# Kernel optimization log

Hardware: AMD Instinct MI355X
Metric: run time of the kernel (lower is better)

The kernel has to match this reference:

```python
"""Two-layer bidirectional hybrid encoder trunk (interleaved token mixers + PEER channel mixer).

Layer i uses token mixer (i mod 2): mixer 0 = short gated convolution (LFM2 style),
mixer 1 = windowed grouped-query attention (+-128 tokens) with per-head sink logit and a
shared T5 relative-position bias. Every layer is followed by a product-key expert
retrieval channel mixer (PEER). Pre-RMSNorm, plain residual adds, final RMSNorm.

Input  x: (BATCH, SEQ, D_MODEL) float32
Output  : (BATCH, SEQ, D_MODEL)
"""
import math
import jax, jax.numpy as jnp
from jax import lax

D_MODEL = 1024
BATCH = 2
SEQ = 8192
DEPTH = 2

N_MIXERS = 2
N_CONV_LAYERS = (DEPTH + N_MIXERS - 1) // N_MIXERS
N_ATTN_LAYERS = DEPTH // N_MIXERS
CONV_WIDTH = 3
N_HEADS = 16
N_KV_HEADS = 4
HEAD_DIM = D_MODEL // N_HEADS
GROUP = N_HEADS // N_KV_HEADS
WINDOW = 128
BLOCK = 128
NEG_INF = -1e30
N_BUCKETS = 32
MAX_DISTANCE = 128
PEER_HEADS = 8
N_KEYS = 128
N_EXPERTS = N_KEYS * N_KEYS
PEER_TOPK = 16
QUERY_DIM = 256
SUB_DIM = QUERY_DIM // 2
PEER_CHUNK = 128
RMS_EPS = 1e-6


def _rmsnorm(x, g):
    xf = x.astype(jnp.float32)
    y = xf * lax.rsqrt(jnp.mean(xf * xf, axis=-1, keepdims=True) + RMS_EPS)
    return (y * g.astype(jnp.float32)).astype(x.dtype)


def _short_conv_mixer(x, w_in, w_conv, w_out):
    gate_b, gate_c, h = jnp.split(x @ w_in, 3, axis=-1)
    y = lax.conv_general_dilated(
        gate_c * h, w_conv[:, None, :].astype(h.dtype),
        window_strides=(1,), padding=((CONV_WIDTH // 2, CONV_WIDTH // 2),),
        dimension_numbers=("NWC", "WIO", "NWC"), feature_group_count=D_MODEL)
    return (gate_b * y) @ w_out


def _t5_bucket(rel):
    half = N_BUCKETS // 2
    max_exact = half // 2
    ret = jnp.where(rel > 0, half, 0)
    n = jnp.abs(rel)
    nf = jnp.maximum(n, 1).astype(jnp.float32)
    large = max_exact + (jnp.log(nf / max_exact) / math.log(MAX_DISTANCE / max_exact)
                         * (half - max_exact)).astype(jnp.int32)
    large = jnp.minimum(large, half - 1)
    return ret + jnp.where(n < max_exact, n, large)


def _windowed_gqa(x, w_qkv, sink, w_o, rel_bias):
    bsz, s, _ = x.shape
    nb = s // BLOCK
    qkv = x @ w_qkv
    q = qkv[..., :N_HEADS * HEAD_DIM].reshape(bsz, nb, BLOCK, N_KV_HEADS, GROUP, HEAD_DIM)
    k = qkv[..., N_HEADS * HEAD_DIM:(N_HEADS + N_KV_HEADS) * HEAD_DIM].reshape(bsz, s, N_KV_HEADS, HEAD_DIM)
    v = qkv[..., (N_HEADS + N_KV_HEADS) * HEAD_DIM:].reshape(bsz, s, N_KV_HEADS, HEAD_DIM)

    def band(t):
        tp = jnp.pad(t, ((0, 0), (BLOCK, BLOCK), (0, 0), (0, 0)))
        tb = tp.reshape(bsz, nb + 2, BLOCK, N_KV_HEADS, HEAD_DIM)
        return jnp.concatenate([tb[:, :-2], tb[:, 1:-1], tb[:, 2:]], axis=2)

    kw, vw = band(k), band(v)
    scores = jnp.einsum("bnqhgd,bnkhd->bnhgqk", q, kw).astype(jnp.float32) / math.sqrt(HEAD_DIM)

    qi = jnp.arange(BLOCK)[:, None]
    kj = jnp.arange(3 * BLOCK)[None, :]
    rel = kj - BLOCK - qi
    bias = rel_bias[_t5_bucket(rel)].astype(jnp.float32)
    bias = jnp.transpose(bias, (2, 0, 1)).reshape(N_KV_HEADS, GROUP, BLOCK, 3 * BLOCK)
    kpos = jnp.arange(nb)[:, None] * BLOCK - BLOCK + jnp.arange(3 * BLOCK)[None, :]
    valid = (jnp.abs(rel) <= WINDOW)[None] & ((kpos >= 0) & (kpos < s))[:, None, :]
    logits = jnp.where(valid[None, :, None, None], scores + bias, NEG_INF)

    sink_logit = jnp.broadcast_to(sink.astype(jnp.float32).reshape(N_KV_HEADS, GROUP, 1, 1),
                                  logits.shape[:-1] + (1,))
    probs = jax.nn.softmax(jnp.concatenate([logits, sink_logit], axis=-1), axis=-1)[..., :-1]
    out = jnp.einsum("bnhgqk,bnkhd->bnqhgd", probs.astype(vw.dtype), vw)
    return out.reshape(bsz, s, N_HEADS * HEAD_DIM) @ w_o


def _peer(xn, w_q, subkeys, u_tab, v_tab):
    bsz, s, d = xn.shape
    t = xn.reshape(-1, d)
    n_tok = t.shape[0]
    q = (t @ w_q).reshape(n_tok, PEER_HEADS, 2, SUB_DIM)
    sc = jnp.einsum("thpd,hpnd->thpn", q, subkeys).astype(jnp.float32)
    sv, si = lax.top_k(sc, PEER_TOPK)
    cand = (sv[:, :, 0, :, None] + sv[:, :, 1, None, :]).reshape(n_tok, PEER_HEADS, PEER_TOPK * PEER_TOPK)
    cidx = (si[:, :, 0, :, None] * N_KEYS + si[:, :, 1, None, :]).reshape(n_tok, PEER_HEADS, PEER_TOPK * PEER_TOPK)
    top_v, pos = lax.top_k(cand, PEER_TOPK)
    idx = jnp.take_along_axis(cidx, pos, axis=-1)
    g = jax.nn.softmax(top_v, axis=-1)

    n_chunks = n_tok // PEER_CHUNK
    n_sel = PEER_HEADS * PEER_TOPK

    def expert_block(args):
        xc, ic, gc = args
        u = jnp.take(u_tab, ic, axis=0)
        h = jnp.einsum("cd,ced->ce", xc, u)
        a = gc.astype(xc.dtype) * jax.nn.gelu(h, approximate=False)
        return jnp.einsum("ce,ced->cd", a, jnp.take(v_tab, ic, axis=0))

    out = lax.map(expert_block, (t.reshape(n_chunks, PEER_CHUNK, d),
                                 idx.reshape(n_chunks, PEER_CHUNK, n_sel),
                                 g.reshape(n_chunks, PEER_CHUNK, n_sel)))
    return out.reshape(bsz, s, d)


def setup_inputs(seed: int = 0) -> dict:
    key = jax.random.key(seed)
    ks = jax.random.split(key, 20)
    D = D_MODEL
    nrm = lambda k, shape, scale: jax.random.normal(k, shape, jnp.float32) * scale
    qkv_cols = (N_HEADS + 2 * N_KV_HEADS) * HEAD_DIM
    return {
        "x": nrm(ks[0], (BATCH, SEQ, D), 1.0),
        "conv_norm_g": 1.0 + nrm(ks[1], (N_CONV_LAYERS, D), 0.02),
        "conv_w_in": nrm(ks[2], (N_CONV_LAYERS, D, 3 * D), D ** -0.5),
        "conv_w": nrm(ks[3], (N_CONV_LAYERS, CONV_WIDTH, D), CONV_WIDTH ** -0.5),
        "conv_w_out": nrm(ks[4], (N_CONV_LAYERS, D, D), D ** -0.5),
        "attn_norm_g": 1.0 + nrm(ks[5], (N_ATTN_LAYERS, D), 0.02),
        "attn_w_qkv": nrm(ks[6], (N_ATTN_LAYERS, D, qkv_cols), D ** -0.5),
        "attn_sink": nrm(ks[7], (N_ATTN_LAYERS, N_HEADS), 0.5),
        "attn_w_o": nrm(ks[8], (N_ATTN_LAYERS, N_HEADS * HEAD_DIM, D), (N_HEADS * HEAD_DIM) ** -0.5),
        "rel_bias": nrm(ks[9], (N_BUCKETS, N_HEADS), 0.1),
        "ffn_norm_g": 1.0 + nrm(ks[10], (DEPTH, D), 0.02),
        "peer_w_q": nrm(ks[11], (DEPTH, D, PEER_HEADS * QUERY_DIM), D ** -0.5),
        "peer_subkeys": nrm(ks[12], (DEPTH, PEER_HEADS, 2, N_KEYS, SUB_DIM), SUB_DIM ** -0.5),
        "peer_u": nrm(ks[13], (DEPTH, N_EXPERTS, D), D ** -0.5),
        "peer_v": nrm(ks[14], (DEPTH, N_EXPERTS, D), D ** -0.5),
        "final_norm_g": 1.0 + nrm(ks[15], (D,), 0.02),
    }


def reference(x, conv_norm_g, conv_w_in, conv_w, conv_w_out, attn_norm_g, attn_w_qkv,
              attn_sink, attn_w_o, rel_bias, ffn_norm_g, peer_w_q, peer_subkeys,
              peer_u, peer_v, final_norm_g):
    for i in range(DEPTH):
        j = i // N_MIXERS
        if i % N_MIXERS == 0:
            x = x + _short_conv_mixer(_rmsnorm(x, conv_norm_g[j]), conv_w_in[j], conv_w[j], conv_w_out[j])
        else:
            x = x + _windowed_gqa(_rmsnorm(x, attn_norm_g[j]), attn_w_qkv[j], attn_sink[j],
                                  attn_w_o[j], rel_bias)
        x = x + _peer(_rmsnorm(x, ffn_norm_g[i]), peer_w_q[i], peer_subkeys[i], peer_u[i], peer_v[i])
    return _rmsnorm(x, final_norm_g)
```

## Files before the change

### kernel.hip

```cpp
#include <hip/hip_runtime.h>
#include <cstdio>
#include <cstdint>
namespace pg8 {
#define PG8_LAS __attribute__((address_space(3)))
typedef unsigned short bf16_t;
typedef short bf16x8 __attribute__((ext_vector_type(8)));
typedef float f32x4 __attribute__((ext_vector_type(4)));
typedef unsigned u32x4 __attribute__((ext_vector_type(4)));
constexpr int BM = 256, BK = 64, HALF = 128, HTB = HALF * BK * 2  , STAGE_BYTES = 8 * HTB, NXCD = 8, WGM = 8;

__host__ __device__ __forceinline__ int lds_byte(int r, int c) { const int st = (r >> 4) * 2 + (c >> 5), rr = r & 15, cc = c & 31, ob = rr * 64 + cc * 2; return st * 1024 + (ob ^ (((ob >> 9) & 1) << 5)); }
__host__ __device__ __forceinline__ void stage_rc(int b, int& R, int& C) { const int st = b / 1024, sb = b % 1024, swz = sb ^ (((sb >> 9) & 1) << 5); R = (st >> 1) * 16 + swz / 64; C = (st & 1) * 32 + (swz % 64) / 2; }
__host__ __device__ __forceinline__ int perm32(int rho) { const int n = rho >> 4, i = rho & 15; return 8 * (i >> 2) + 4 * n + (i & 3); }

struct Unit { int pm, pn; };
struct Gemm { const bf16_t* A; const bf16_t* Bt; int M, N, K; };

struct StaticOrder {
    int nM, nN, nwg, G, c;
    __host__ __device__ void init(int M, int N, int G_, int c_) { nM = M / BM; nN = N / BM; nwg = nM * nN; G = G_; c = c_; }
    __host__ __device__ bool next(int i, Unit& u) const {
        const long L = (long)i * G + c; if (L >= nwg) return false;
        int wgid = (int)L; { const int q = nwg / NXCD, r = nwg % NXCD, xcd = wgid % NXCD, off = wgid / NXCD; wgid = (xcd < r ? xcd * (q + 1) : r * (q + 1) + (xcd - r) * q) + off; }
        const int nig = WGM * nN, gid = wgid / nig, fm = gid * WGM, gsz = (nM - fm) < WGM ? (nM - fm) : WGM;
        u.pm = fm + ((wgid % nig) % gsz); u.pn = (wgid % nig) / gsz; return true;
    }
    __device__ __forceinline__ void a_ready(const Unit&) const {}
    __device__ __forceinline__ void done(const Unit&) const {}
};

__device__ __forceinline__ unsigned cvt_pk_bf16(float lo, float hi) { unsigned r; asm volatile("v_cvt_pk_bf16_f32 %0, %1, %2" : "=v"(r) : "v"(lo), "v"(hi)); return r; }
typedef unsigned u32x2 __attribute__((ext_vector_type(2)));
__device__ __forceinline__ float row_rstd(const float* ss, int row) {
    const f32x4* p = (const f32x4*)(ss + (size_t)row * 16);
    const f32x4 a = p[0], b = p[1], c = p[2], d = p[3];
    const float s = (((a[0] + a[1]) + (a[2] + a[3])) + ((b[0] + b[1]) + (b[2] + b[3]))) + (((c[0] + c[1]) + (c[2] + c[3])) + ((d[0] + d[1]) + (d[2] + d[3])));
    return __builtin_amdgcn_rsqf(s * (1.0f / 1024.0f) + 1e-6f);
}
struct EpiBf16RS {
    static constexpr bool PERM = true, AFTER_DRAIN = false;
    bf16_t* O0; int ld0; int nt0; bf16_t* O1; bf16_t* O2; int ld1; const float* ss;
    __device__ __forceinline__ void operator()(const f32x4 (&acc)[2][2][4][2], const Unit& u, int wr, int wc, int fr, int fq) const {
        bf16_t* base; int ld, colt;
        if (u.pn < nt0) { base = O0; ld = ld0; colt = u.pn * BM; } else if (u.pn == nt0) { base = O1; ld = ld1; colt = 0; } else { base = O2; ld = ld1; colt = (u.pn - nt0 - 1) * BM; }
        const int row0 = u.pm * BM + wr * 64 + fr, col0 = colt + wc * 32 + 8 * fq;
#pragma unroll
        for (int ai = 0; ai < 2; ++ai)
#pragma unroll
            for (int m = 0; m < 4; ++m) { const int row = row0 + ai * HALF + m * 16; const float rs = row_rstd(ss, row); bf16_t* rowp = base + (size_t)row * ld + col0;
#pragma unroll
                for (int bj = 0; bj < 2; ++bj) { const f32x4 v0 = acc[ai][bj][m][0] * rs, v1 = acc[ai][bj][m][1] * rs;
                    u32x4 w; w.x = cvt_pk_bf16(v0[0], v0[1]); w.y = cvt_pk_bf16(v0[2], v0[3]); w.z = cvt_pk_bf16(v1[0], v1[1]); w.w = cvt_pk_bf16(v1[2], v1[3]);
                    *(u32x4*)(rowp + bj * HALF) = w; } }
    }
};
struct EpiResid {
    static constexpr bool PERM = false, AFTER_DRAIN = false;
    const float* base; float* out; bf16_t* xb; float* ss;
    __device__ __forceinline__ void operator()(const f32x4 (&acc)[2][2][4][2], const Unit& u, int wr, int wc, int fr, int fq) const {
        const int row0 = u.pm * BM + wr * 64 + fr, col0 = u.pn * BM + wc * 32 + 4 * fq;
#pragma unroll
        for (int ai = 0; ai < 2; ++ai)
#pragma unroll
            for (int m = 0; m < 4; ++m) { const int row = row0 + ai * HALF + m * 16; float sq = 0.f;
#pragma unroll
                for (int bj = 0; bj < 2; ++bj)
#pragma unroll
                    for (int n = 0; n < 2; ++n) { const size_t off = (size_t)row * 1024 + col0 + bj * HALF + n * 16;
                        const f32x4 o = *(const f32x4*)(base + off) + acc[ai][bj][m][n];
                        *(f32x4*)(out + off) = o; sq += (o[0] * o[0] + o[1] * o[1]) + (o[2] * o[2] + o[3] * o[3]);
                        u32x2 w; w.x = cvt_pk_bf16(o[0], o[1]); w.y = cvt_pk_bf16(o[2], o[3]); *(u32x2*)(xb + off) = w; }
                sq += __shfl_xor(sq, 16); sq += __shfl_xor(sq, 32);
                if (fq == 0) ss[(size_t)row * 16 + u.pn * 4 + wc] = sq; }
    }
};

template <class Epi, class Sched, bool ALIGN_EPI = false, bool SP2 = false>
__device__ __forceinline__ void gemm_phase(PG8_LAS unsigned char* lds, const Gemm g, const Sched& S, const Epi& E) {
    const int tid = threadIdx.x, wid = __builtin_amdgcn_readfirstlane(tid >> 6), lane = tid & 63, wr = wid >> 2, wc = wid & 3, fr = lane & 15, fq = lane >> 4;
    const int K = g.K, nt = K / BK;
    unsigned voffA[2], voffB[2];
#pragma unroll
    for (int i = 0; i < 2; ++i) { int R, C; stage_rc(tid * 16 + i * 8192, R, C); const int Rb = Epi::PERM ? ((R & ~31) + perm32(R & 31)) : R;
        voffA[i] = (unsigned)(R * K + C) * 2u; voffB[i] = (unsigned)(Rb * K + C) * 2u; }
    const size_t kstep = (size_t)(BK * 2);
    const size_t hstep = (size_t)HALF * K * 2;
    const size_t tstep = 2 * hstep;
    const unsigned ldsw = (unsigned)wid * 1024u;
    const int aoff = lds_byte(wr * 64 + fr, fq * 8), boff = lds_byte(wc * 32 + fr, fq * 8);
#define PG8_SA(b, h) (((b) * 2 + (h)) * HTB)
#define PG8_SB(b, h) ((4 + (b) * 2 + (h)) * HTB)
#define PG8_STAGE(bufoff, gbase, voff) do { _Pragma("unroll") for (int _i = 0; _i < 2; ++_i) \
        __builtin_amdgcn_global_load_lds((const unsigned*)((const char*)(gbase) + (voff)[_i]), (PG8_LAS unsigned*)(lds + (bufoff) + ldsw + _i * 8192), 16, 0, 0); } while (0)
#define PG8_LDA(dst, b, h) do { _Pragma("unroll") for (int m = 0; m < 4; ++m) _Pragma("unroll") for (int k = 0; k < 2; ++k) dst[m][k] = *(const PG8_LAS bf16x8*)(lds + PG8_SA(b, h) + aoff + m * 2048 + k * 1024); } while (0)
#define PG8_LDB(dst, b, h) do { _Pragma("unroll") for (int n = 0; n < 2; ++n) _Pragma("unroll") for (int k = 0; k < 2; ++k) dst[n][k] = *(const PG8_LAS bf16x8*)(lds + PG8_SB(b, h) + boff + n * 2048 + k * 1024); } while (0)
#define PG8_MMA(ai, bj, At, Bt) do { __builtin_amdgcn_s_setprio(1); _Pragma("unroll") for (int m = 0; m < 4; ++m) _Pragma("unroll") for (int n = 0; n < 2; ++n) _Pragma("unroll") for (int k = 0; k < 2; ++k) \
        acc[ai][bj][m][n] = __builtin_amdgcn_mfma_f32_16x16x32_bf16(Bt[n][k], At[m][k], acc[ai][bj][m][n], 0, 0, 0); __builtin_amdgcn_s_setprio(0); } while (0)
#define PG8_WAIT_V(n) asm volatile("s_waitcnt vmcnt(" #n ")" ::: "memory")
#define PG8_WAIT_L(n) asm volatile("s_waitcnt lgkmcnt(" #n ")" ::: "memory")
#define PG8_BAR __builtin_amdgcn_s_barrier()
#define PG8_SCHED __builtin_amdgcn_sched_barrier(0)
    Unit cur, nxt; int ui = 0;
    if (!S.next(0, cur)) return;
    f32x4 acc[2][2][4][2];
#pragma unroll
    for (int a = 0; a < 2; ++a)
#pragma unroll
        for (int b = 0; b < 2; ++b)
#pragma unroll
            for (int m = 0; m < 4; ++m)
#pragma unroll
                for (int n = 0; n < 2; ++n) acc[a][b][m][n] = (f32x4){0.f, 0.f, 0.f, 0.f};
    bf16x8 At[4][2], B0[2][2], B1[2][2];
    const char* cA = (const char*)g.A + (size_t)cur.pm * tstep; const char* cB = (const char*)g.Bt + (size_t)cur.pn * tstep;
    S.a_ready(cur);
    if constexpr (SP2) {
        PG8_STAGE(PG8_SB(0, 0), cB, voffB); PG8_STAGE(PG8_SB(0, 1), cB + hstep, voffB); PG8_STAGE(PG8_SA(0, 0), cA, voffA); PG8_STAGE(PG8_SA(0, 1), cA + hstep, voffA);
        if (wr == 1) PG8_BAR;
        PG8_WAIT_V(2); PG8_BAR;
        PG8_STAGE(PG8_SB(1, 0), cB + kstep, voffB); PG8_STAGE(PG8_SA(1, 0), cA + kstep, voffA); PG8_STAGE(PG8_SB(1, 1), cB + hstep + kstep, voffB);
        PG8_WAIT_V(6); PG8_BAR;
    } else {
        PG8_STAGE(PG8_SB(0, 0), cB, voffB); PG8_STAGE(PG8_SA(0, 0), cA, voffA); PG8_STAGE(PG8_SB(0, 1), cB + hstep, voffB); PG8_STAGE(PG8_SA(0, 1), cA + hstep, voffA);
        if (wr == 1) PG8_BAR;
        PG8_WAIT_V(4); PG8_BAR;
        PG8_STAGE(PG8_SB(1, 0), cB + kstep, voffB); PG8_STAGE(PG8_SA(1, 0), cA + kstep, voffA); PG8_STAGE(PG8_SB(1, 1), cB + hstep + kstep, voffB);
        PG8_WAIT_V(6); PG8_BAR;
    }
    for (;;) {
        const bool has_next = S.next(ui + 1, nxt);
        const char* nA = has_next ? (const char*)g.A + (size_t)nxt.pm * tstep : cA; const char* nB = has_next ? (const char*)g.Bt + (size_t)nxt.pn * tstep : cB;
        for (int t = 0; t < nt; t += 2) {
            const bool last = (t == nt - 2);
            const char* a1 = cA + (size_t)(t + 1) * kstep;
            const char* a2 = last ? nA : cA + (size_t)(t + 2) * kstep; const char* b2 = last ? nB : cB + (size_t)(t + 2) * kstep;
            const char* a3 = a2 + kstep; const char* b3 = b2 + kstep;
            if (last && has_next) S.a_ready(nxt);
            if constexpr (SP2) {
            PG8_LDB(B0, 0, 0); PG8_LDB(B1, 0, 1); PG8_SCHED; PG8_LDA(At, 0, 0); PG8_STAGE(PG8_SA(1, 1), a1 + hstep, voffA);
            PG8_WAIT_V(8); PG8_WAIT_L(0); PG8_BAR; PG8_MMA(0, 0, At, B0); PG8_MMA(0, 1, At, B1); PG8_BAR; PG8_SCHED;
            PG8_LDA(At, 0, 1); PG8_STAGE(PG8_SB(0, 0), b2, voffB); PG8_STAGE(PG8_SB(0, 1), b2 + hstep, voffB); PG8_STAGE(PG8_SA(0, 0), a2, voffA);
            PG8_WAIT_V(8); PG8_WAIT_L(0); PG8_BAR; PG8_MMA(1, 0, At, B0); PG8_MMA(1, 1, At, B1); PG8_BAR; PG8_SCHED;
            PG8_LDB(B0, 1, 0); PG8_LDB(B1, 1, 1); PG8_SCHED; PG8_LDA(At, 1, 0); PG8_STAGE(PG8_SA(0, 1), a2 + hstep, voffA);
            PG8_WAIT_V(8); PG8_WAIT_L(0); PG8_BAR; PG8_MMA(0, 0, At, B0); PG8_MMA(0, 1, At, B1); PG8_BAR; PG8_SCHED;
            PG8_LDA(At, 1, 1); PG8_STAGE(PG8_SB(1, 0), b3, voffB); PG8_STAGE(PG8_SB(1, 1), b3 + hstep, voffB); PG8_STAGE(PG8_SA(1, 0), a3, voffA);
            PG8_WAIT_V(8); PG8_WAIT_L(0); PG8_BAR; PG8_MMA(1, 0, At, B0); PG8_MMA(1, 1, At, B1); PG8_BAR; PG8_SCHED;
            } else {
            PG8_LDB(B0, 0, 0); PG8_SCHED; PG8_LDA(At, 0, 0); PG8_STAGE(PG8_SA(1, 1), a1 + hstep, voffA);
            PG8_WAIT_L(8); PG8_BAR; PG8_WAIT_L(0); PG8_MMA(0, 0, At, B0); PG8_BAR; PG8_SCHED;
            PG8_LDB(B1, 0, 1); PG8_STAGE(PG8_SB(0, 0), b2, voffB);
            PG8_BAR; PG8_WAIT_L(0); PG8_MMA(0, 1, At, B1); PG8_BAR;
            PG8_LDA(At, 0, 1); PG8_STAGE(PG8_SA(0, 0), a2, voffA);
            PG8_BAR; PG8_WAIT_L(0); PG8_MMA(1, 0, At, B0); PG8_BAR; PG8_SCHED;
            PG8_STAGE(PG8_SB(0, 1), b2 + hstep, voffB);
            PG8_WAIT_V(6); PG8_BAR; PG8_MMA(1, 1, At, B1); PG8_BAR;
            PG8_LDB(B0, 1, 0); PG8_SCHED; PG8_LDA(At, 1, 0); PG8_STAGE(PG8_SA(0, 1), a2 + hstep, voffA);
            PG8_WAIT_L(8); PG8_BAR; PG8_WAIT_L(0); PG8_MMA(0, 0, At, B0); PG8_BAR; PG8_SCHED;
            PG8_LDB(B1, 1, 1); PG8_STAGE(PG8_SB(1, 0), b3, voffB);
            PG8_BAR; PG8_WAIT_L(0); PG8_MMA(0, 1, At, B1); PG8_BAR;
            PG8_LDA(At, 1, 1); PG8_STAGE(PG8_SA(1, 0), a3, voffA);
            PG8_BAR; PG8_WAIT_L(0); PG8_MMA(1, 0, At, B0); PG8_BAR; PG8_SCHED;
            PG8_STAGE(PG8_SB(1, 1), b3 + hstep, voffB);
            PG8_WAIT_V(6); PG8_BAR; PG8_MMA(1, 1, At, B1); PG8_BAR;
            }
        }
        if constexpr (ALIGN_EPI) { if (wr == 0) PG8_BAR; }
        if constexpr (!Epi::AFTER_DRAIN) { E(acc, cur, wr, wc, fr, fq); S.done(cur); }
        if (!has_next) break;
#pragma unroll
        for (int a = 0; a < 2; ++a)
#pragma unroll
            for (int b = 0; b < 2; ++b)
#pragma unroll
                for (int m = 0; m < 4; ++m)
#pragma unroll
                    for (int n = 0; n < 2; ++n) acc[a][b][m][n] = (f32x4){0.f, 0.f, 0.f, 0.f};
        cur = nxt; cA = nA; cB = nB; ++ui;
        if constexpr (ALIGN_EPI) { if (wr == 1) PG8_BAR; }
    }
    PG8_WAIT_V(0);
    if constexpr (!ALIGN_EPI) { if (wr == 0) PG8_BAR; }
    PG8_BAR;
    if constexpr (Epi::AFTER_DRAIN) { E.fused(acc, cur, wr, wc, fr, fq, lds, wid, lane); S.done(cur); }
#undef PG8_SA
#undef PG8_SB
#undef PG8_STAGE
#undef PG8_LDA
#undef PG8_LDB
#undef PG8_MMA
#undef PG8_WAIT_V
#undef PG8_WAIT_L
#undef PG8_BAR
#undef PG8_SCHED
}
}

constexpr int NWAVES = 8;
constexpr int BATCH = 2, SEQ = 8192, D = 1024, T = BATCH * SEQ;
constexpr int NIN = 3072, NQKV = 1536, NPQ = 2048, NEXP = 16384;
constexpr float LOG2E = 1.4426950408889634f;
constexpr float QSCALE = 0.125f * LOG2E;
constexpr float NEGBIG = -1e30f;
#ifndef MK_PER_PHASE
#define MK_PER_PHASE 0
#endif
constexpr int NPH = 18;
#ifndef REP_MASK
#define REP_MASK 0
#endif
#define REPS(k) for (int rep_ = 0; rep_ < (((REP_MASK) >> (k)) & 1) + 1; ++rep_)

constexpr size_t MiB = 1u << 20;
constexpr size_t WS_CTL = 0, CTL_ZERO_BYTES = 65536;
constexpr size_t WS_WIN = 1 * MiB, WS_WOUT = 7 * MiB, WS_WQKV = 9 * MiB, WS_WO = 12 * MiB, WS_WPQ = 14 * MiB, WS_SK = 22 * MiB;
constexpr size_t WS_SS = 23 * MiB;
constexpr size_t WS_IDX = 28 * MiB, WS_GATE = 36 * MiB, WS_XB = 44 * MiB, WS_Y = 76 * MiB, WS_U = 108 * MiB, WS_V = 172 * MiB;
constexpr size_t WS_G1 = 236 * MiB, WS_PQ = 332 * MiB, WS_Q = 396 * MiB, WS_K = 428 * MiB, WS_VV = 436 * MiB, WS_AO = 444 * MiB, WS_END = 476 * MiB;
constexpr size_t WS_HP = WS_G1, WS_A = WS_G1 + 64 * MiB;
constexpr int CW_BAR = 4096;
constexpr int CW_WQ = 8192;

constexpr int RING_BYTES = 131072;
constexpr int LDSCTL_OFF = RING_BYTES, MISC_OFF = LDSCTL_OFF + 320;
constexpr int LDS_BYTES = 147456;

#define LAS __attribute__((address_space(3)))
typedef unsigned short bf16;
typedef unsigned v4u __attribute__((ext_vector_type(4)));
typedef unsigned v2u __attribute__((ext_vector_type(2)));
typedef float f32x4 __attribute__((ext_vector_type(4)));
typedef float f32x2 __attribute__((ext_vector_type(2)));
typedef float f32x16 __attribute__((ext_vector_type(16)));
typedef short bf16x8 __attribute__((ext_vector_type(8)));
typedef __bf16 bf16x2_t __attribute__((ext_vector_type(2)));
#define LDS_WAIT() asm volatile("s_waitcnt lgkmcnt(0)" ::: "memory")
#define DI __device__ __forceinline__

DI unsigned pk2(float lo, float hi) { f32x2 v = {lo, hi}; bf16x2_t b = __builtin_convertvector(v, bf16x2_t); return __builtin_bit_cast(unsigned, b); }
DI float bf_lo(unsigned u) { return __uint_as_float(u << 16); }
DI float bf_hi(unsigned u) { return __uint_as_float(u & 0xffff0000u); }
DI float wave_sum(float v) {
#pragma unroll
    for (int o = 1; o < 64; o <<= 1) v += __shfl_xor(v, o);
    return v;
}
#define XB_TMO      128
#define XB_XCNT(j)  (256  + 64 * (j))
#define XB_XSUB(j)  (1280 + 64 * (j))
#define XB_XGEN(j)  (2304 + 64 * (j))
#define XB_TOP      3328
#define XB_TOPGEN   3392
#define XCD_BAR_WORDS 3456
#define XB_SPIN_CAP (1u << 18)

__device__ __forceinline__ unsigned xb_ld(unsigned* p)              { return __hip_atomic_load(p, __ATOMIC_RELAXED, __HIP_MEMORY_SCOPE_AGENT); }
__device__ __forceinline__ unsigned xb_add(unsigned* p, unsigned v) { return __hip_atomic_fetch_add(p, v, __ATOMIC_RELAXED, __HIP_MEMORY_SCOPE_AGENT); }
__device__ __forceinline__ unsigned xb_xcc_id() { return (unsigned)__builtin_amdgcn_s_getreg((3 << 11) | 20) & 0xFu; }
#define XB_SPIN(cond, bar) do { unsigned _sp = 0; while (cond) { __builtin_amdgcn_s_sleep(1); \
    if ((++_sp & 255u) == 0u) { if (xb_ld(&(bar)[XB_TMO])) break; if (_sp > XB_SPIN_CAP) { atomicAdd(&(bar)[XB_TMO], 1u); break; } } } } while (0)

struct XcdBarrier {
    unsigned* bar; unsigned x;
    volatile LAS unsigned* st;
};

__device__ __forceinline__ XcdBarrier xcd_barrier_post(unsigned* bar, volatile LAS unsigned* st) {
    XcdBarrier b; b.bar = bar; b.x = xb_xcc_id(); b.st = st;
    if (threadIdx.x == 0) (void)xb_add(&bar[XB_XCNT(b.x)], 1u);
    return b;
}
__device__ __forceinline__ void xcd_barrier_complete(unsigned* bar, unsigned x, unsigned& nloc, unsigned& nx) {
    const unsigned G = gridDim.x * gridDim.y * gridDim.z;
    unsigned sum, cnt, mine, sp = 0u;
    for (;;) {
        sum = 0u; cnt = 0u; mine = 0u;
#pragma unroll
        for (unsigned j = 0; j < 16; ++j) { const unsigned c = xb_ld(&bar[XB_XCNT(j)]); sum += c; cnt += (c > 0u) ? 1u : 0u; mine = (j == x) ? c : mine; }
        if (sum == G) break;
        __builtin_amdgcn_s_sleep(1);
        if ((++sp & 255u) == 0u) { if (xb_ld(&bar[XB_TMO])) break; if (sp > XB_SPIN_CAP) { atomicAdd(&bar[XB_TMO], 1u); break; } }
    }
    nloc = mine > 0u ? mine : 1u; nx = cnt > 0u ? cnt : 1u;
}

__device__ __forceinline__ void xcd_barrier(const XcdBarrier& b) {
    asm volatile("s_waitcnt vmcnt(0)" ::: "memory");
    __syncthreads();
    if (threadIdx.x == 0) {
        unsigned* bar = b.bar;
        __builtin_amdgcn_s_waitcnt(0);
        unsigned nloc = b.st[0], nx = b.st[1];
        if (nloc == 0u) { xcd_barrier_complete(bar, b.x, nloc, nx); b.st[0] = nloc; b.st[1] = nx; }
        const unsigned old = xb_add(&bar[XB_XSUB(b.x)], 1u);
        const unsigned gen = old / nloc;
        if (old + 1u == (gen + 1u) * nloc) {
            __builtin_amdgcn_fence(__ATOMIC_RELEASE, "agent");
            asm volatile("s_waitcnt vmcnt(0)" ::: "memory");
            const unsigned og = xb_add(&bar[XB_TOP], 1u);
            const unsigned tg = og / nx;
            if (og + 1u == (tg + 1u) * nx) xb_add(&bar[XB_TOPGEN], 1u);
            else XB_SPIN(xb_ld(&bar[XB_TOPGEN]) == tg, bar);
            __builtin_amdgcn_fence(__ATOMIC_ACQUIRE, "agent");
            xb_add(&bar[XB_XGEN(b.x)], 1u);
            asm volatile("s_waitcnt vmcnt(0)" ::: "memory");
        } else {
            XB_SPIN(xb_ld(&bar[XB_XGEN(b.x)]) == gen, bar);
            __builtin_amdgcn_fence(__ATOMIC_ACQUIRE, "agent");
            asm volatile("s_waitcnt vmcnt(0)" ::: "memory");
        }
    }
    __syncthreads();
}

DI void p0_transpose_item(const float* W, int K, int N, bf16* WT, LAS float* scr, int item, int lane, const float* gain, int nscaled, float cscale) {
    const int nblk = N / 32, kb = item / nblk, nb = item % nblk, k0 = 64 * kb, n0 = 32 * nb;
    float tv[32];
#pragma unroll
    for (int i = 0; i < 32; ++i) tv[i] = W[(size_t)(k0 + 2 * i + (lane >> 5)) * N + n0 + (lane & 31)];
#pragma unroll
    for (int i = 0; i < 32; ++i) { const int kk = 2 * i + (lane >> 5); float v = tv[i]; if (gain) v *= gain[k0 + kk]; scr[kk * 33 + (lane & 31)] = v; }
    LDS_WAIT();
    const int c = lane & 7;
#pragma unroll
    for (int j = 0; j < 4; ++j) { const int n = (lane >> 3) + 8 * j; const LAS float* s = scr + (8 * c) * 33 + n; const float cs = (n0 + n < nscaled) ? cscale : 1.f;
        v4u o; o.x = pk2(s[0 * 33] * cs, s[1 * 33] * cs); o.y = pk2(s[2 * 33] * cs, s[3 * 33] * cs); o.z = pk2(s[4 * 33] * cs, s[5 * 33] * cs); o.w = pk2(s[6 * 33] * cs, s[7 * 33] * cs);
        *(v4u*)(WT + (size_t)(n0 + n) * K + k0 + 8 * c) = o; }
    LDS_WAIT();
}
struct P0Args { const float *x, *conv_g, *w_in, *w_out, *attn_g, *w_qkv, *w_o, *ffn_g, *w_pq, *subk, *pu, *pv;
                bf16 *WinT, *WoutT, *WqkvT, *WoT, *WpqT, *SKb; unsigned char *U8, *V8; bf16* XB; float* SS0; };
DI void p0_prologue(const P0Args& a, LAS unsigned char* lds, int vcu, int G, int wave, int lane, int tid) {
    LAS float* scr = (LAS float*)(lds + wave * 16384);
    const int gw = vcu * NWAVES + wave, NGW = G * NWAVES;
    constexpr int I_IN = 16 * (NIN / 32), I_OUT = 16 * (D / 32), I_QKV = 16 * (NQKV / 32), I_O = I_OUT, I_PQ = 16 * (NPQ / 32);
    constexpr int NITEMS = I_IN + I_OUT + I_QKV + I_O + 2 * I_PQ;
    for (int it = gw; it < NITEMS; it += NGW) {
        int r = it;
        if (r < I_IN) { p0_transpose_item(a.w_in, D, NIN, a.WinT, scr, r, lane, a.conv_g, 0, 1.f); continue; } r -= I_IN;
        if (r < I_OUT) { p0_transpose_item(a.w_out, D, D, a.WoutT, scr, r, lane, nullptr, 0, 1.f); continue; } r -= I_OUT;
        if (r < I_QKV) { p0_transpose_item(a.w_qkv, D, NQKV, a.WqkvT, scr, r, lane, a.attn_g, 1024, QSCALE); continue; } r -= I_QKV;
        if (r < I_O) { p0_transpose_item(a.w_o, D, D, a.WoT, scr, r, lane, nullptr, 0, 1.f); continue; } r -= I_O;
        if (r < I_PQ) { p0_transpose_item(a.w_pq, D, NPQ, a.WpqT, scr, r, lane, a.ffn_g, 0, 1.f); continue; } r -= I_PQ;
        p0_transpose_item(a.w_pq + (size_t)D * NPQ, D, NPQ, a.WpqT + (size_t)NPQ * D, scr, r, lane, a.ffn_g + D, 0, 1.f);
    }
    const size_t gt = (size_t)vcu * (NWAVES * 64) + tid, NGT = (size_t)G * NWAVES * 64;
    constexpr size_t C_SK = (size_t)2 * 8 * 2 * 128 * 128 / 8;
    for (size_t c = gt; c < C_SK; c += NGT) { const f32x4 v0 = *(const f32x4*)(a.subk + c * 8), v1 = *(const f32x4*)(a.subk + c * 8 + 4);
        v4u o; o.x = pk2(v0[0], v0[1]); o.y = pk2(v0[2], v0[3]); o.z = pk2(v1[0], v1[1]); o.w = pk2(v1[2], v1[3]); *(v4u*)(a.SKb + c * 8) = o; }
    { const size_t gwv = (size_t)gw, NB = (size_t)2 * NEXP * D / 2048;
      for (size_t blk = gwv; blk < 2 * NB; blk += (size_t)NGW) { const bool isv = blk >= NB; const size_t bb = isv ? blk - NB : blk; const int layer = (int)(bb / (NB / 2));
        const float* src = (isv ? a.pv : a.pu) + bb * 2048; unsigned char* dst = (isv ? a.V8 : a.U8) + bb * 2048;
        f32x4 v[8];
#pragma unroll
        for (int j = 0; j < 8; ++j) v[j] = __builtin_nontemporal_load((const f32x4*)(src + 256 * j) + lane);
#pragma unroll
        for (int j = 0; j < 8; ++j) { unsigned w;
            if (isv) { const f32x4 t = v[j] * 1024.0f; int wi = __builtin_amdgcn_cvt_pk_fp8_f32(t[0], t[1], 0, false); wi = __builtin_amdgcn_cvt_pk_fp8_f32(t[2], t[3], wi, true); w = (unsigned)wi; }
            else { const f32x4 g = *((const f32x4*)(a.ffn_g + layer * D + 256 * (j & 3)) + lane); const f32x4 t = v[j] * g * 512.0f; w = 0u;
#pragma unroll
                for (int e = 0; e < 4; ++e) { const int qi = (int)__builtin_rintf(fminf(fmaxf(t[e], -127.f), 127.f)); w |= ((unsigned)qi & 0xffu) << (8 * e); } }
            *((unsigned*)(dst + 256 * j) + lane) = w; } } }
    for (int m0 = 2 * gw; m0 < T; m0 += 2 * NGW) {
        f32x4 v[2][4]; float s2[2];
#pragma unroll
        for (int r = 0; r < 2; ++r)
#pragma unroll
            for (int j = 0; j < 4; ++j) v[r][j] = *((const f32x4*)(a.x + (size_t)(m0 + r) * D) + lane + 64 * j);
#pragma unroll
        for (int r = 0; r < 2; ++r) { float s = 0.f;
#pragma unroll
            for (int j = 0; j < 4; ++j) s += (v[r][j][0] * v[r][j][0] + v[r][j][1] * v[r][j][1]) + (v[r][j][2] * v[r][j][2] + v[r][j][3] * v[r][j][3]);
            s2[r] = wave_sum(s); }
#pragma unroll
        for (int r = 0; r < 2; ++r) { const int m = m0 + r;
            v2u* o8 = (v2u*)(a.XB + (size_t)m * D) + lane;
#pragma unroll
            for (int j = 0; j < 4; ++j) { v2u w; w.x = pk2(v[r][j][0], v[r][j][1]); w.y = pk2(v[r][j][2], v[r][j][3]); o8[64 * j] = w; }
            if (lane < 4) { f32x4 z = {0.f, 0.f, 0.f, 0.f}; ((f32x4*)(a.SS0 + (size_t)(2 * T + m) * 16))[lane] = z; ((f32x4*)(a.SS0 + (size_t)(4 * T + m) * 16))[lane] = z;
                if (lane == 0) z[0] = s2[r]; ((f32x4*)(a.SS0 + (size_t)m * 16))[lane] = z; } }
    }
}

DI void conv_gate_phase(const bf16* G1, const float* cw, bf16* Y, int vcu, int G, int tid) {
    const size_t gt = (size_t)vcu * (NWAVES * 64) + tid, NGT = (size_t)G * NWAVES * 64;
    for (size_t c = gt; c < (size_t)T * (D / 8); c += NGT) {
        const int t = (int)(c / (D / 8)), d0 = (int)(c % (D / 8)) * 8, ts = t % SEQ;
        const v4u gb = *(const v4u*)(G1 + (size_t)t * NIN + d0);
        float acc[8];
#pragma unroll
        for (int i = 0; i < 8; ++i) acc[i] = 0.f;
#pragma unroll
        for (int w = 0; w < 3; ++w) { const int tt = ts + w - 1;
            if (tt >= 0 && tt < SEQ) {
                const v4u gc = *(const v4u*)(G1 + (size_t)(t + w - 1) * NIN + D + d0), hh = *(const v4u*)(G1 + (size_t)(t + w - 1) * NIN + 2 * D + d0);
                const f32x4 w0 = *(const f32x4*)(cw + w * D + d0), w1 = *(const f32x4*)(cw + w * D + d0 + 4);
                acc[0] += w0[0] * (bf_lo(gc.x) * bf_lo(hh.x)); acc[1] += w0[1] * (bf_hi(gc.x) * bf_hi(hh.x));
                acc[2] += w0[2] * (bf_lo(gc.y) * bf_lo(hh.y)); acc[3] += w0[3] * (bf_hi(gc.y) * bf_hi(hh.y));
                acc[4] += w1[0] * (bf_lo(gc.z) * bf_lo(hh.z)); acc[5] += w1[1] * (bf_hi(gc.z) * bf_hi(hh.z));
                acc[6] += w1[2] * (bf_lo(gc.w) * bf_lo(hh.w)); acc[7] += w1[3] * (bf_hi(gc.w) * bf_hi(hh.w)); } }
        v4u o; o.x = pk2(acc[0] * bf_lo(gb.x), acc[1] * bf_hi(gb.x)); o.y = pk2(acc[2] * bf_lo(gb.y), acc[3] * bf_hi(gb.y));
        o.z = pk2(acc[4] * bf_lo(gb.z), acc[5] * bf_hi(gb.z)); o.w = pk2(acc[6] * bf_lo(gb.w), acc[7] * bf_hi(gb.w));
        *(v4u*)(Y + (size_t)t * D + d0) = o;
    }
}

template <int CTRL> DI unsigned dppu(unsigned v) { return (unsigned)__builtin_amdgcn_update_dpp(0, (int)v, CTRL, 0xf, 0xf, false); }
DI unsigned umax(unsigned a, unsigned b) { return a > b ? a : b; }
DI unsigned umin(unsigned a, unsigned b) { return a < b ? a : b; }
DI unsigned rowmax_u(unsigned v) { v = umax(v, dppu<0x128>(v)); v = umax(v, dppu<0x124>(v)); v = umax(v, dppu<0x122>(v)); v = umax(v, dppu<0x121>(v)); return v; }
DI float rowsum_f(float v) { v += __uint_as_float(dppu<0x128>(__float_as_uint(v))); v += __uint_as_float(dppu<0x124>(__float_as_uint(v))); v += __uint_as_float(dppu<0x122>(__float_as_uint(v))); v += __uint_as_float(dppu<0x121>(__float_as_uint(v))); return v; }
DI unsigned f2key(float f) { const unsigned u = __float_as_uint(f); return u ^ ((unsigned)((int)u >> 31) | 0x80000000u); }
DI float key2f(unsigned k) { const unsigned u = (k & 0x80000000u) ? (k ^ 0x80000000u) : ~k; return __uint_as_float(u); }
DI unsigned cand_ij(int c) {
    unsigned i, j;
    if (c < 16) { i = 0; j = c; } else if (c < 24) { i = 1; j = c - 16; } else if (c < 29) { i = 2; j = c - 24; } else if (c < 33) { i = 3; j = c - 29; }
    else if (c < 36) { i = 4; j = c - 33; } else if (c < 38) { i = 5; j = c - 36; } else if (c < 40) { i = 6; j = c - 38; } else if (c < 42) { i = 7; j = c - 40; }
    else { i = 8 + (c - 42); j = 0; }
    return (i & 15u) | (j << 4);
}
#define CE_DESC(a, b) do { const unsigned _hi = umax(a, b), _lo = umin(a, b); a = _hi; b = _lo; } while (0)
DI void route_phase(const bf16* PQ, const bf16* SK, unsigned short* IDX, float* GATE, LAS unsigned char* lds, int vcu, int G, int wave, int lane, int tid) {
    const int fr = lane & 15, fq = lane >> 4;
    LAS unsigned char* TAB = lds;
    LAS unsigned char* SKL = lds + 256;
    if (tid < 64) TAB[tid] = (unsigned char)(tid < 50 ? cand_ij(tid) : 0xff);
    LAS unsigned* gcnt = (LAS unsigned*)(lds + 128);
    constexpr int NITEM = (T / 128) * 8;
    for (int item0 = vcu; item0 < NITEM; ) {
        const int h = item0 & 7; int nrun = 0;
        for (int it = item0; it < NITEM && (it & 7) == h; it += G) ++nrun;
        __syncthreads();
        for (int c = tid; c < 2 * 128 * 16; c += NWAVES * 64) { const int row = c >> 4, c16 = c & 15;
            *(LAS v4u*)(SKL + row * 272 + c16 * 16) = *(const v4u*)(SK + (size_t)(h * 256 + row) * 128 + c16 * 8); }
        if (tid == 0) *gcnt = 0u;
        __syncthreads();
      for (;;) {
        unsigned grp = 0u; if (lane == 0) grp = __hip_atomic_fetch_add(gcnt, 1u, __ATOMIC_RELAXED, __HIP_MEMORY_SCOPE_WORKGROUP);
        grp = (unsigned)__builtin_amdgcn_readfirstlane((int)grp);
        if (grp >= (unsigned)(nrun * 8)) break;
        const int tile = (item0 + (int)(grp >> 3) * G) >> 3, t0 = tile * 128 + (int)(grp & 7u) * 16;
        unsigned res[2][4];
#pragma unroll
        for (int p = 0; p < 2; ++p) {
            bf16x8 af[4];
#pragma unroll
            for (int ks = 0; ks < 4; ++ks) af[ks] = *(const bf16x8*)(PQ + (size_t)(t0 + fr) * NPQ + h * 256 + p * 128 + ks * 32 + fq * 8);
            f32x4 acc[8];
#pragma unroll
            for (int n = 0; n < 8; ++n) { acc[n] = (f32x4){0.f, 0.f, 0.f, 0.f};
#pragma unroll
                for (int ks = 0; ks < 4; ++ks) { const bf16x8 bfr = *(const LAS bf16x8*)(SKL + (p * 128 + n * 16 + fr) * 272 + ks * 64 + fq * 16);
                    acc[n] = __builtin_amdgcn_mfma_f32_16x16x32_bf16(af[ks], bfr, acc[n], 0, 0, 0); } }
            unsigned L[4][8];
#pragma unroll
            for (int r = 0; r < 4; ++r)
#pragma unroll
                for (int n = 0; n < 8; ++n) L[r][n] = (f2key(acc[n][r]) & ~127u) | (unsigned)(127 - (16 * n + fr));
#define CE4(i, j) do { _Pragma("unroll") for (int r = 0; r < 4; ++r) CE_DESC(L[r][i], L[r][j]); } while (0)
            CE4(0, 1); CE4(2, 3); CE4(4, 5); CE4(6, 7);
            CE4(0, 2); CE4(1, 3); CE4(4, 6); CE4(5, 7);
            CE4(1, 2); CE4(5, 6); CE4(0, 4); CE4(3, 7);
            CE4(1, 5); CE4(2, 6);
            CE4(1, 4); CE4(3, 6);
            CE4(2, 4); CE4(3, 5);
            CE4(3, 4);
#undef CE4
            unsigned rr[4] = {0u, 0u, 0u, 0u};
#pragma unroll
            for (int k = 0; k < 16; ++k) {
                unsigned gm[4];
#pragma unroll
                for (int r = 0; r < 4; ++r) gm[r] = umax(L[r][0], dppu<0x128>(L[r][0]));
#pragma unroll
                for (int r = 0; r < 4; ++r) gm[r] = umax(gm[r], dppu<0x124>(gm[r]));
#pragma unroll
                for (int r = 0; r < 4; ++r) gm[r] = umax(gm[r], dppu<0x122>(gm[r]));
#pragma unroll
                for (int r = 0; r < 4; ++r) gm[r] = umax(gm[r], dppu<0x121>(gm[r]));
#pragma unroll
                for (int r = 0; r < 4; ++r) { rr[r] = (fr == k) ? gm[r] : rr[r]; const bool pop = (L[r][0] == gm[r]);
#pragma unroll
                    for (int n = 0; n < 7; ++n) L[r][n] = pop ? L[r][n + 1] : L[r][n];
                    L[r][7] = pop ? 0u : L[r][7]; }
            }
#pragma unroll
            for (int r = 0; r < 4; ++r) res[p][r] = rr[r];
        }
        const int gbase = (lane & 48) * 4;
        unsigned ck[4][4];
#pragma unroll
        for (int r = 0; r < 4; ++r)
#pragma unroll
            for (int s = 0; s < 4; ++s) { const int c = fr + 16 * s; const unsigned tb = TAB[c & 63];
                const unsigned k0 = (unsigned)__builtin_amdgcn_ds_bpermute(gbase + (int)(tb & 15u) * 4, (int)res[0][r]);
                const unsigned k1 = (unsigned)__builtin_amdgcn_ds_bpermute(gbase + (int)((tb >> 4) & 15u) * 4, (int)res[1][r]);
                const float v = key2f((k0 & ~127u) | 64u) + key2f((k1 & ~127u) | 64u);
                ck[r][s] = (c < 50) ? ((f2key(v) & ~63u) | (unsigned)(63 - c)) : 0u; }
        unsigned sel[4] = {0u, 0u, 0u, 0u};
#pragma unroll
        for (int k = 0; k < 16; ++k) {
            unsigned gm[4];
#pragma unroll
            for (int r = 0; r < 4; ++r) { const unsigned lm = umax(umax(ck[r][0], ck[r][1]), umax(ck[r][2], ck[r][3])); gm[r] = umax(lm, dppu<0x128>(lm)); }
#pragma unroll
            for (int r = 0; r < 4; ++r) gm[r] = umax(gm[r], dppu<0x124>(gm[r]));
#pragma unroll
            for (int r = 0; r < 4; ++r) gm[r] = umax(gm[r], dppu<0x122>(gm[r]));
#pragma unroll
            for (int r = 0; r < 4; ++r) gm[r] = umax(gm[r], dppu<0x121>(gm[r]));
#pragma unroll
            for (int r = 0; r < 4; ++r) { sel[r] = (fr == k) ? gm[r] : sel[r];
#pragma unroll
                for (int s = 0; s < 4; ++s) ck[r][s] = (ck[r][s] == gm[r]) ? 0u : ck[r][s]; }
        }
#pragma unroll
        for (int r = 0; r < 4; ++r) {
            const int t = t0 + 4 * fq + r;
            const int cs = 63 - (int)(sel[r] & 63u); const unsigned tb = TAB[cs & 63];
            const unsigned k0 = (unsigned)__builtin_amdgcn_ds_bpermute(gbase + (int)(tb & 15u) * 4, (int)res[0][r]);
            const unsigned k1 = (unsigned)__builtin_amdgcn_ds_bpermute(gbase + (int)((tb >> 4) & 15u) * 4, (int)res[1][r]);
            const int e = (127 - (int)(k0 & 127u)) * 128 + (127 - (int)(k1 & 127u));
            const float val = key2f((sel[r] & ~63u) | 32u), top = key2f((rowmax_u(sel[r]) & ~63u) | 32u);
            const float ex = __builtin_amdgcn_exp2f((val - top) * LOG2E), sum = rowsum_f(ex);
            IDX[(size_t)t * 128 + h * 16 + fr] = (unsigned short)e; GATE[(size_t)t * 128 + h * 16 + fr] = ex / sum;
        }
      }
        item0 += nrun * G;
    }
}

DI float dot8(v4u x, v4u u, float acc) {
    acc += bf_lo(x.x) * bf_lo(u.x); acc += bf_hi(x.x) * bf_hi(u.x); acc += bf_lo(x.y) * bf_lo(u.y); acc += bf_hi(x.y) * bf_hi(u.y);
    acc += bf_lo(x.z) * bf_lo(u.z); acc += bf_hi(x.z) * bf_hi(u.z); acc += bf_lo(x.w) * bf_lo(u.w); acc += bf_hi(x.w) * bf_hi(u.w);
    return acc;
}
DI void fma8(float* acc, float a, v4u v) {
    acc[0] += a * bf_lo(v.x); acc[1] += a * bf_hi(v.x); acc[2] += a * bf_lo(v.y); acc[3] += a * bf_hi(v.y);
    acc[4] += a * bf_lo(v.z); acc[5] += a * bf_hi(v.z); acc[6] += a * bf_lo(v.w); acc[7] += a * bf_hi(v.w);
}
DI f32x2 fp8lo(unsigned w) { return __builtin_amdgcn_cvt_pk_f32_fp8((int)w, false); }
DI f32x2 fp8hi(unsigned w) { return __builtin_amdgcn_cvt_pk_f32_fp8((int)w, true); }

template <int CTRL> DI float dppf(float v) { return __uint_as_float(dppu<CTRL>(__float_as_uint(v))); }
struct UTok { v4u xa, xb; v4u uw[16]; };
DI void u_issue(UTok& S, const unsigned char* U8s, const unsigned short* IDX, const bf16* XB, int t, int s, int lane) {
    const int g = lane >> 3, k = lane & 7;
    const int i0 = IDX[(size_t)t * 128 + lane], i1 = IDX[(size_t)t * 128 + 64 + lane];
    const v4u* xr = (const v4u*)(XB + (size_t)t * D + 128 * s + 16 * k);
    S.xa = xr[0]; S.xb = xr[1];
#pragma unroll
    for (int i = 0; i < 16; ++i) { const unsigned idx = (unsigned)__builtin_amdgcn_ds_bpermute((8 * (i & 7) + g) * 4, i < 8 ? i0 : i1);
        S.uw[i] = *(const v4u*)(U8s + (idx * 1024u + 16u * (unsigned)k)); }
}
DI void u_compute(const UTok& S, float* HPs, int t, int lane) {
    const int g = lane >> 3, k = lane & 7;
    const v4u xa = S.xa, xb = S.xb;
    float xv[16];
    xv[0] = bf_lo(xa.x); xv[1] = bf_hi(xa.x); xv[2] = bf_lo(xa.y); xv[3] = bf_hi(xa.y); xv[4] = bf_lo(xa.z); xv[5] = bf_hi(xa.z); xv[6] = bf_lo(xa.w); xv[7] = bf_hi(xa.w);
    xv[8] = bf_lo(xb.x); xv[9] = bf_hi(xb.x); xv[10] = bf_lo(xb.y); xv[11] = bf_hi(xb.y); xv[12] = bf_lo(xb.z); xv[13] = bf_hi(xb.z); xv[14] = bf_lo(xb.w); xv[15] = bf_hi(xb.w);
    float am = 0.f;
#pragma unroll
    for (int i = 0; i < 16; ++i) am = fmaxf(am, __builtin_fabsf(xv[i]));
    am = fmaxf(am, dppf<0xB1>(am)); am = fmaxf(am, dppf<0x4E>(am)); am = fmaxf(am, dppf<0x141>(am));
    am = fmaxf(am, 1e-20f);
    const float qs = 127.0f / am, dq = am * (1.0f / (127.0f * 512.0f));
    unsigned xq[4];
#pragma unroll
    for (int q = 0; q < 4; ++q) { unsigned w = 0u;
#pragma unroll
        for (int e = 0; e < 4; ++e) { const int qi = (int)__builtin_rintf(xv[4 * q + e] * qs); w |= ((unsigned)qi & 0xffu) << (8 * e); }
        xq[q] = w; }
    int p[16];
#pragma unroll
    for (int i = 0; i < 16; ++i) { int a0 = __builtin_amdgcn_sdot4((int)xq[0], (int)S.uw[i][0], 0, false), a1 = __builtin_amdgcn_sdot4((int)xq[1], (int)S.uw[i][1], 0, false);
        a0 = __builtin_amdgcn_sdot4((int)xq[2], (int)S.uw[i][2], a0, false); a1 = __builtin_amdgcn_sdot4((int)xq[3], (int)S.uw[i][3], a1, false);
        p[i] = a0 + a1; }
    const bool h4 = k >= 4, h1 = k & 1, h2 = k & 2;
    int q8[8], q4[4], q2[2];
#pragma unroll
    for (int j = 0; j < 8; ++j) { const int keep = h4 ? p[8 + j] : p[j], send = h4 ? p[j] : p[8 + j]; q8[j] = keep + (int)dppu<0x141>((unsigned)send); }
#pragma unroll
    for (int j = 0; j < 4; ++j) { const int keep = h1 ? q8[4 + j] : q8[j], send = h1 ? q8[j] : q8[4 + j]; q4[j] = keep + (int)dppu<0xB1>((unsigned)send); }
#pragma unroll
    for (int j = 0; j < 2; ++j) { const int keep = h2 ? q4[2 + j] : q4[j], send = h2 ? q4[j] : q4[2 + j]; q2[j] = keep + (int)dppu<0x4E>((unsigned)send); }
    const int ib = (h4 ? 8 : 0) + (h1 ? 4 : 0) + (h2 ? 2 : 0);
    HPs[(size_t)t * 128 + 8 * ib + g] = (float)q2[0] * dq; HPs[(size_t)t * 128 + 8 * ib + 8 + g] = (float)q2[1] * dq;
}
struct VTok { v4u vw[16]; float av[16]; };
DI void v_issue(VTok& S, const unsigned char* V8s, const unsigned short* IDX, const float* A, int t, int lane) {
    const int g = lane >> 3, k = lane & 7;
    const int i0 = IDX[(size_t)t * 128 + lane], i1 = IDX[(size_t)t * 128 + 64 + lane];
    const float a0 = A[(size_t)t * 128 + lane], a1 = A[(size_t)t * 128 + 64 + lane];
#pragma unroll
    for (int i = 0; i < 16; ++i) { const int ad = (8 * (i & 7) + g) * 4; const int idx = __builtin_amdgcn_ds_bpermute(ad, i < 8 ? i0 : i1);
        S.av[i] = __uint_as_float((unsigned)__builtin_amdgcn_ds_bpermute(ad, (int)__float_as_uint(i < 8 ? a0 : a1)));
        S.vw[i] = *(const v4u*)(V8s + ((unsigned)idx * 1024u + 16u * (unsigned)k)); }
}
template <bool FINAL>
DI void v_compute(const VTok& S, float* xf, bf16* XB, float* ss_out, int t, int s, int lane) {
    const int k = lane & 7;
    const bool b3 = lane & 8, b4 = lane & 16, b5 = lane & 32;
    const int col = 128 * s + 16 * k + (b3 ? 8 : 0) + (b4 ? 4 : 0) + (b5 ? 2 : 0);
    float* xo = xf + (size_t)t * D + col;
    f32x2 o = *(const f32x2*)xo;
    f32x2 acc[8];
#pragma unroll
    for (int i = 0; i < 8; ++i) acc[i] = (f32x2){0.f, 0.f};
#pragma unroll
    for (int i = 0; i < 16; ++i) { const f32x2 a2 = {S.av[i], S.av[i]};
#pragma unroll
        for (int q = 0; q < 4; ++q) { acc[2 * q] = __builtin_elementwise_fma(a2, fp8lo(S.vw[i][q]), acc[2 * q]); acc[2 * q + 1] = __builtin_elementwise_fma(a2, fp8hi(S.vw[i][q]), acc[2 * q + 1]); } }
    float v[16];
#pragma unroll
    for (int i = 0; i < 8; ++i) { v[2 * i] = acc[i].x; v[2 * i + 1] = acc[i].y; }
    float v8[8], v4[4], v2[2];
#pragma unroll
    for (int j = 0; j < 8; ++j) { const float keep = b3 ? v[8 + j] : v[j], send = b3 ? v[j] : v[8 + j]; v8[j] = keep + __shfl_xor(send, 8); }
#pragma unroll
    for (int j = 0; j < 4; ++j) { const float keep = b4 ? v8[4 + j] : v8[j], send = b4 ? v8[j] : v8[4 + j]; v4[j] = keep + __shfl_xor(send, 16); }
#pragma unroll
    for (int j = 0; j < 2; ++j) { const float keep = b5 ? v4[2 + j] : v4[j], send = b5 ? v4[j] : v4[2 + j]; v2[j] = keep + __shfl_xor(send, 32); }
    o.x += v2[0]; o.y += v2[1];
    *(f32x2*)xo = o;
    if (!FINAL) *(unsigned*)(XB + (size_t)t * D + col) = pk2(o.x, o.y);
    const float sq = wave_sum(o.x * o.x + o.y * o.y);
    if (lane == 0) ss_out[(size_t)t * 16 + s] = sq;
}
constexpr int XG = 8, XNG = T / XG;
DI unsigned wave_ticket(unsigned* head, int lane) {
    unsigned v = 0u; if (lane == 0) v = __hip_atomic_fetch_add(head, 1u, __ATOMIC_RELAXED, __HIP_MEMORY_SCOPE_AGENT);
    return (unsigned)__builtin_amdgcn_readfirstlane((int)v);
}
template <int PASS, bool FINAL>
DI void sliced_pass(const unsigned char* TAB, const unsigned short* IDX, const bf16* XBc, bf16* XBw, float* HP, const float* A, float* xf, float* ss_out,
                    unsigned* heads, unsigned* census, volatile LAS unsigned* slot, int wave, int lane, int tid) {
    const int own = (int)(xb_xcc_id() & 7u);
    __syncthreads();
    if (tid == 0) { unsigned all = 1u;
#pragma unroll 1
        for (int q = 0; q < 8; ++q) { const unsigned n = xb_ld(census + XB_XCNT(q)) + xb_ld(census + XB_XCNT(q + 8)); all &= (n > 0u) ? 1u : 0u; }
        slot[1] = all; }
    __syncthreads();
    const int nds = slot[1] ? 1 : 8;
#pragma unroll 1
    for (int ds = 0; ds < nds; ++ds) { const int s = (own + ds) & 7;
        unsigned* head = heads + 64 * s; const unsigned char* Ts = TAB + 128 * s;
        unsigned tk = wave_ticket(head, lane);
        if (tk >= (unsigned)XNG) continue;
        int t0 = (int)tk * XG;
        if (PASS == 0) { float* HPs = HP + (size_t)s * T * 128;
            UTok P, Q; u_issue(P, Ts, IDX, XBc, t0, s, lane);
            for (;;) { const unsigned nxt = wave_ticket(head, lane); int nt0 = 0;
#pragma unroll 1
                for (int j = 0; j < XG; j += 2) { u_issue(Q, Ts, IDX, XBc, t0 + j + 1, s, lane); u_compute(P, HPs, t0 + j, lane);
                    if (j + 2 < XG) u_issue(P, Ts, IDX, XBc, t0 + j + 2, s, lane); else { nt0 = (int)nxt * XG; if (nxt < (unsigned)XNG) u_issue(P, Ts, IDX, XBc, nt0, s, lane); }
                    u_compute(Q, HPs, t0 + j + 1, lane); }
                if (nxt >= (unsigned)XNG) break; t0 = nt0; }
        } else {
            VTok P, Q; v_issue(P, Ts, IDX, A, t0, lane);
            for (;;) { const unsigned nxt = wave_ticket(head, lane); int nt0 = 0;
#pragma unroll 1
                for (int j = 0; j < XG; j += 2) { v_issue(Q, Ts, IDX, A, t0 + j + 1, lane); v_compute<FINAL>(P, xf, XBw, ss_out, t0 + j, s, lane);
                    if (j + 2 < XG) v_issue(P, Ts, IDX, A, t0 + j + 2, lane); else { nt0 = (int)nxt * XG; if (nxt < (unsigned)XNG) v_issue(P, Ts, IDX, A, nt0, lane); }
                    v_compute<FINAL>(Q, xf, XBw, ss_out, t0 + j + 1, s, lane); }
                if (nxt >= (unsigned)XNG) break; t0 = nt0; }
        } }
}
DI void reduce_phase(const float* HP, const float* GATE, const float* ss_in, float* A, int vcu, int G, int tid) {
    const size_t gt = (size_t)vcu * (NWAVES * 64) + tid, NGT = (size_t)G * NWAVES * 64;
    for (size_t c = gt; c < (size_t)T * 128; c += NGT) { float h = 0.f;
#pragma unroll
        for (int s = 0; s < 8; ++s) h += HP[(size_t)s * T * 128 + c];
        h *= pg8::row_rstd(ss_in, (int)(c >> 7));
        A[c] = (1.0f / 1024.0f) * GATE[c] * (0.5f * h * (1.f + erff(h * 0.70710678118654752f))); }
}
DI void final_phase(const float* ss, float* xf, const float* fin_g, int vcu, int G, int wave, int lane) {
    for (int m = vcu * NWAVES + wave; m < T; m += G * NWAVES) { const float rf = pg8::row_rstd(ss, m);
        f32x4* xr = (f32x4*)(xf + (size_t)m * D) + lane;
#pragma unroll
        for (int j = 0; j < 4; ++j) xr[64 * j] = xr[64 * j] * rf * *((const f32x4*)fin_g + lane + 64 * j); }
}

DI int t5_bucket(int rel) {
    const int n = rel < 0 ? -rel : rel; int b;
    if (n < 8) b = n; else if (n < 12) b = 8; else if (n < 16) b = 9; else if (n < 23) b = 10; else if (n < 32) b = 11; else if (n < 46) b = 12; else if (n < 64) b = 13; else if (n < 91) b = 14; else b = 15;
    return b + (rel > 0 ? 16 : 0);
}
DI int crow(int reg, int h) { return (reg & 3) + 8 * (reg >> 2) + 4 * h; }
constexpr int AT_KL = 0, AT_KSTR = 144, AT_VT = 384 * AT_KSTR  , AT_VSTR = 776, AT_BT = AT_VT + 64 * AT_VSTR  , AT_END = AT_BT + 4 * 512 * 4;
static_assert(AT_END <= RING_BYTES, "attention LDS");
DI void attn_phase(const bf16* Qg, const bf16* Kg, const bf16* Vg, bf16* AO, const float* rel_bias, const float* sink, LAS unsigned char* lds, int vcu, int G, int wave, int lane, int tid) {
    const int r = lane & 31, h = lane >> 5;
    for (int unit = vcu; unit < BATCH * 4 * (SEQ / 128); unit += G) {
        const int b = unit / 256, kvh = (unit % 256) / 64, blk = unit % 64;
        __syncthreads();
        for (int c = tid; c < 384 * 8; c += NWAVES * 64) { const int row = c >> 3, c8 = c & 7, ts = blk * 128 - 128 + row;
            v4u kv = {0u, 0u, 0u, 0u}, vv = {0u, 0u, 0u, 0u};
            if (ts >= 0 && ts < SEQ) { const size_t g = (size_t)(b * SEQ + ts) * 256 + kvh * 64 + c8 * 8; kv = *(const v4u*)(Kg + g); vv = *(const v4u*)(Vg + g); }
            *(LAS v4u*)(lds + AT_KL + row * AT_KSTR + c8 * 16) = kv;
            LAS unsigned short* vt = (LAS unsigned short*)(lds + AT_VT) + (c8 * 8) * (AT_VSTR / 2) + row;
            vt[0 * (AT_VSTR / 2)] = (unsigned short)(vv.x & 0xffffu); vt[1 * (AT_VSTR / 2)] = (unsigned short)(vv.x >> 16);
            vt[2 * (AT_VSTR / 2)] = (unsigned short)(vv.y & 0xffffu); vt[3 * (AT_VSTR / 2)] = (unsigned short)(vv.y >> 16);
            vt[4 * (AT_VSTR / 2)] = (unsigned short)(vv.z & 0xffffu); vt[5 * (AT_VSTR / 2)] = (unsigned short)(vv.z >> 16);
            vt[6 * (AT_VSTR / 2)] = (unsigned short)(vv.w & 0xffffu); vt[7 * (AT_VSTR / 2)] = (unsigned short)(vv.w >> 16); }
        for (int c = tid; c < 4 * 512; c += NWAVES * 64) { const int g = c >> 9, i = c & 511, rel = i - 255;
            float v = NEGBIG; if (rel >= -128 && rel <= 128) v = rel_bias[t5_bucket(rel) * 16 + kvh * 4 + g] * LOG2E;
            *(LAS float*)(lds + AT_BT + c * 4) = v; }
        __syncthreads();
        const int g = wave >> 1, qh = wave & 1, head = kvh * 4 + g;
        const float sinkl = sink[head] * LOG2E;
        bf16x8 qf[2][4];
#pragma unroll
        for (int qt = 0; qt < 2; ++qt)
#pragma unroll
            for (int s = 0; s < 4; ++s) qf[qt][s] = *(const bf16x8*)(Qg + (size_t)(b * SEQ + blk * 128 + qh * 64 + qt * 32 + r) * D + head * 64 + s * 16 + h * 8);
        float m[2] = {sinkl, sinkl}, l[2] = {0.f, 0.f};
        f32x16 o[2][2];
#pragma unroll
        for (int qt = 0; qt < 2; ++qt)
#pragma unroll
            for (int dt = 0; dt < 2; ++dt)
#pragma unroll
                for (int i = 0; i < 16; ++i) o[qt][dt][i] = 0.f;
        int kt_lo = 2 * qh, kt_hi = 2 * qh + 9;
        if (blk == 0 && kt_lo < 4) kt_lo = 4;
        if (blk == SEQ / 128 - 1 && kt_hi > 7) kt_hi = 7;
#pragma unroll 1
        for (int kt = kt_lo; kt <= kt_hi; ++kt) {
            bf16x8 kf[4];
#pragma unroll
            for (int s = 0; s < 4; ++s) kf[s] = *(const LAS bf16x8*)(lds + AT_KL + (32 * kt + r) * AT_KSTR + s * 32 + h * 16);
            bf16x8 vf[2][2];
#pragma unroll
            for (int dt = 0; dt < 2; ++dt)
#pragma unroll
                for (int s2 = 0; s2 < 2; ++s2) { const LAS unsigned char* vp = lds + AT_VT + (32 * dt + r) * AT_VSTR + (32 * kt + 16 * s2 + 4 * h) * 2;
                    const v2u lo = *(const LAS v2u*)vp, hi2 = *(const LAS v2u*)(vp + 16); v4u w = {lo.x, lo.y, hi2.x, hi2.y}; vf[dt][s2] = __builtin_bit_cast(bf16x8, w); }
#pragma unroll
            for (int qt = 0; qt < 2; ++qt) {
                f32x16 s;
                const LAS float* bt = (const LAS float*)(lds + AT_BT) + g * 512 + 127 + 32 * kt + 4 * h - (64 * qh + 32 * qt + r);
#pragma unroll
                for (int i = 0; i < 16; ++i) s[i] = bt[(i & 3) + 8 * (i >> 2)];
#pragma unroll
                for (int k4 = 0; k4 < 4; ++k4) s = __builtin_amdgcn_mfma_f32_32x32x16_bf16(kf[k4], qf[qt][k4], s, 0, 0, 0);
                float mx = s[0];
#pragma unroll
                for (int i = 1; i < 16; ++i) mx = fmaxf(mx, s[i]);
                mx = fmaxf(mx, __shfl_xor(mx, 32));
                const float mn = fmaxf(m[qt], mx), al = __builtin_amdgcn_exp2f(m[qt] - mn); m[qt] = mn;
                float ps = 0.f;
#pragma unroll
                for (int i = 0; i < 16; ++i) { s[i] = __builtin_amdgcn_exp2f(s[i] - mn); ps += s[i]; }
                l[qt] = l[qt] * al + ps;
#pragma unroll
                for (int dt = 0; dt < 2; ++dt)
#pragma unroll
                    for (int i = 0; i < 16; ++i) o[qt][dt][i] *= al;
                bf16x8 pf[2];
#pragma unroll
                for (int s2 = 0; s2 < 2; ++s2) { v4u w; w.x = pk2(s[8 * s2 + 0], s[8 * s2 + 1]); w.y = pk2(s[8 * s2 + 2], s[8 * s2 + 3]); w.z = pk2(s[8 * s2 + 4], s[8 * s2 + 5]); w.w = pk2(s[8 * s2 + 6], s[8 * s2 + 7]); pf[s2] = __builtin_bit_cast(bf16x8, w); }
#pragma unroll
                for (int dt = 0; dt < 2; ++dt)
#pragma unroll
                    for (int s2 = 0; s2 < 2; ++s2) o[qt][dt] = __builtin_amdgcn_mfma_f32_32x32x16_bf16(vf[dt][s2], pf[s2], o[qt][dt], 0, 0, 0);
            }
        }
#pragma unroll
        for (int qt = 0; qt < 2; ++qt) {
            const float lt = l[qt] + __shfl_xor(l[qt], 32) + __builtin_amdgcn_exp2f(sinkl - m[qt]), inv = 1.0f / lt;
            bf16* op = AO + (size_t)(b * SEQ + blk * 128 + qh * 64 + qt * 32 + r) * D + head * 64 + 4 * h;
#pragma unroll
            for (int dt = 0; dt < 2; ++dt)
#pragma unroll
                for (int gq = 0; gq < 4; ++gq) { v2u w; w.x = pk2(o[qt][dt][4 * gq] * inv, o[qt][dt][4 * gq + 1] * inv); w.y = pk2(o[qt][dt][4 * gq + 2] * inv, o[qt][dt][4 * gq + 3] * inv);
                    *(v2u*)(op + 32 * dt + 8 * gq) = w; }
        }
    }
}

struct Args { const float* in[16]; float* out; unsigned char* ws; int ph_lo, ph_hi; };
__global__ void __launch_bounds__(NWAVES * 64, 2) fwd_kernel(Args args) {
    extern __shared__ __attribute__((aligned(16))) unsigned char lds_raw[];
    LAS unsigned char* lds = (LAS unsigned char*)lds_raw;
    volatile LAS unsigned* MISC = (volatile LAS unsigned*)(lds + MISC_OFF);
    const int tid = threadIdx.x, lane = tid & 63, wave = __builtin_amdgcn_readfirstlane(tid >> 6);
    const int G = gridDim.x; const int bx = blockIdx.x; const int vcu = (G % 8 == 0) ? (bx % 8) * (G / 8) + bx / 8 : bx;
    unsigned char* ws = args.ws;
    unsigned* ctl = (unsigned*)(ws + WS_CTL);
    const float* x = args.in[0]; const float* conv_g = args.in[1]; const float* w_in = args.in[2]; const float* conv_w = args.in[3]; const float* w_out = args.in[4];
    const float* attn_g = args.in[5]; const float* w_qkv = args.in[6]; const float* sink = args.in[7]; const float* w_o = args.in[8]; const float* rel_bias = args.in[9];
    const float* ffn_g = args.in[10]; const float* w_pq = args.in[11]; const float* subk = args.in[12]; const float* pu = args.in[13]; const float* pv = args.in[14]; const float* fin_g = args.in[15];
    float* out = args.out;
    bf16* WinT = (bf16*)(ws + WS_WIN); bf16* WoutT = (bf16*)(ws + WS_WOUT); bf16* WqkvT = (bf16*)(ws + WS_WQKV); bf16* WoT = (bf16*)(ws + WS_WO); bf16* WpqT = (bf16*)(ws + WS_WPQ); bf16* SKb = (bf16*)(ws + WS_SK);
    float* SS = (float*)(ws + WS_SS); unsigned short* IDX = (unsigned short*)(ws + WS_IDX); float* HP = (float*)(ws + WS_HP); float* AA = (float*)(ws + WS_A); float* GATE = (float*)(ws + WS_GATE);
    bf16* XB = (bf16*)(ws + WS_XB); bf16* Y = (bf16*)(ws + WS_Y); unsigned char* U8 = ws + WS_U; unsigned char* V8 = ws + WS_V;
    bf16* G1 = (bf16*)(ws + WS_G1); bf16* PQ = (bf16*)(ws + WS_PQ); bf16* Qb = (bf16*)(ws + WS_Q); bf16* Kb = (bf16*)(ws + WS_K); bf16* VVb = (bf16*)(ws + WS_VV); bf16* AO = (bf16*)(ws + WS_AO);
    float* SS0 = SS; float* SS1 = SS + (size_t)T * 16; float* SS2 = SS + (size_t)2 * T * 16; float* SS3 = SS + (size_t)3 * T * 16; float* SS4 = SS + (size_t)4 * T * 16;

    for (int u = tid; u < (LDS_BYTES - LDSCTL_OFF) / 4; u += NWAVES * 64) ((LAS unsigned*)(lds + LDSCTL_OFF))[u] = 0u;
    __syncthreads();
    XcdBarrier bar; bar.bar = ctl + CW_BAR; bar.x = 0; bar.st = nullptr;
    if (!MK_PER_PHASE) bar = xcd_barrier_post(ctl + CW_BAR, MISC + 8);
    const int lo = args.ph_lo, hi = args.ph_hi;
#define IN(k) (lo <= (k) && (k) < hi)
#define SEAM(k) do { if (IN(k) && IN((k) + 1)) xcd_barrier(bar); } while (0)

    if (IN(0)) REPS(0) {
        P0Args a{x, conv_g, w_in, w_out, attn_g, w_qkv, w_o, ffn_g, w_pq, subk, pu, pv, WinT, WoutT, WqkvT, WoT, WpqT, SKb, U8, V8, XB, SS0};
        p0_prologue(a, lds, vcu, G, wave, lane, tid);
    }
    SEAM(0);
    if (IN(1)) REPS(1) {
        pg8::Gemm g{XB, WinT, T, NIN, D}; pg8::StaticOrder S; S.init(T, NIN, G, bx);
        pg8::EpiBf16RS E{G1, NIN, NIN / 256, nullptr, nullptr, 0, SS0};
        pg8::gemm_phase<pg8::EpiBf16RS, pg8::StaticOrder, true, true>(lds, g, S, E);
    }
    SEAM(1);
    if (IN(2)) REPS(2) conv_gate_phase(G1, conv_w, Y, vcu, G, tid);
    SEAM(2);
    if (IN(3)) REPS(3) {
        pg8::Gemm g{Y, WoutT, T, D, D}; pg8::StaticOrder S; S.init(T, D, G, bx);
        pg8::EpiResid E{x, out, XB, SS1};
        pg8::gemm_phase<pg8::EpiResid, pg8::StaticOrder, true, true>(lds, g, S, E);
    }
    SEAM(3);
    if (IN(4)) REPS(4) {
        pg8::Gemm g{XB, WpqT, T, NPQ, D}; pg8::StaticOrder S; S.init(T, NPQ, G, bx);
        pg8::EpiBf16RS E{PQ, NPQ, NPQ / 256, nullptr, nullptr, 0, SS1};
        pg8::gemm_phase<pg8::EpiBf16RS, pg8::StaticOrder, true, true>(lds, g, S, E);
    }
    SEAM(4);
    if (IN(5)) REPS(5) route_phase(PQ, SKb, IDX, GATE, lds, vcu, G, wave, lane, tid);
    SEAM(5);
    if (IN(6)) sliced_pass<0, false>(U8, IDX, XB, XB, HP, AA, out, SS2, ctl + CW_WQ + 64 * 0, ctl + CW_BAR, MISC + 12, wave, lane, tid);
    SEAM(6);
    if (IN(7)) reduce_phase(HP, GATE, SS1, AA, vcu, G, tid);
    SEAM(7);
    if (IN(8)) sliced_pass<1, false>(V8, IDX, XB, XB, HP, AA, out, SS2, ctl + CW_WQ + 64 * 8, ctl + CW_BAR, MISC + 12, wave, lane, tid);
    SEAM(8);
    if (IN(9)) REPS(9) {
        pg8::Gemm g{XB, WqkvT, T, NQKV, D}; pg8::StaticOrder S; S.init(T, NQKV, G, bx);
        pg8::EpiBf16RS E{Qb, D, 4, Kb, VVb, 256, SS2};
        pg8::gemm_phase<pg8::EpiBf16RS, pg8::StaticOrder, true, true>(lds, g, S, E);
    }
    SEAM(9);
    if (IN(10)) REPS(10) attn_phase(Qb, Kb, VVb, AO, rel_bias, sink, lds, vcu, G, wave, lane, tid);
    SEAM(10);
    if (IN(11)) {
        pg8::Gemm g{AO, WoT, T, D, D}; pg8::StaticOrder S; S.init(T, D, G, bx);
        pg8::EpiResid E{out, out, XB, SS3};
        pg8::gemm_phase<pg8::EpiResid, pg8::StaticOrder, true, true>(lds, g, S, E);
    }
    SEAM(11);
    if (IN(12)) REPS(12) {
        pg8::Gemm g{XB, WpqT + (size_t)NPQ * D, T, NPQ, D}; pg8::StaticOrder S; S.init(T, NPQ, G, bx);
        pg8::EpiBf16RS E{PQ, NPQ, NPQ / 256, nullptr, nullptr, 0, SS3};
        pg8::gemm_phase<pg8::EpiBf16RS, pg8::StaticOrder, true, true>(lds, g, S, E);
    }
    SEAM(12);
    if (IN(13)) REPS(13) route_phase(PQ, SKb + (size_t)8 * 2 * 128 * 128, IDX, GATE, lds, vcu, G, wave, lane, tid);
    SEAM(13);
    if (IN(14)) sliced_pass<0, true>(U8 + (size_t)NEXP * D, IDX, XB, XB, HP, AA, out, SS4, ctl + CW_WQ + 64 * 16, ctl + CW_BAR, MISC + 12, wave, lane, tid);
    SEAM(14);
    if (IN(15)) reduce_phase(HP, GATE, SS3, AA, vcu, G, tid);
    SEAM(15);
    if (IN(16)) sliced_pass<1, true>(V8 + (size_t)NEXP * D, IDX, XB, XB, HP, AA, out, SS4, ctl + CW_WQ + 64 * 24, ctl + CW_BAR, MISC + 12, wave, lane, tid);
    SEAM(16);
    if (IN(17)) final_phase(SS4, out, fin_g, vcu, G, wave, lane);
#undef IN
#undef SEAM
}

extern "C" void kernel_launch(void* const* d_in, const int* in_sizes, int n_in, void* d_out, int out_size, void* d_ws, size_t ws_size, hipStream_t stream) {
    static int grid = 0;
    if (grid == 0) {
        if (n_in != 16 || in_sizes[0] != T * D || out_size != T * D || ws_size < WS_END) { fprintf(stderr, "kernel_launch: unexpected shapes (n_in %d, in0 %d, out %d, ws %zu)\n", n_in, n_in > 0 ? in_sizes[0] : -1, out_size, ws_size); grid = -1; return; }
        int dev = 0, cus = 0, per_cu = 0;
        if (hipGetDevice(&dev) != hipSuccess || hipDeviceGetAttribute(&cus, hipDeviceAttributeMultiprocessorCount, dev) != hipSuccess) { grid = -1; return; }
        if (hipFuncSetAttribute((const void*)fwd_kernel, hipFuncAttributeMaxDynamicSharedMemorySize, LDS_BYTES) != hipSuccess) { fprintf(stderr, "kernel_launch: hipFuncSetAttribute failed\n"); grid = -1; return; }
        if (hipOccupancyMaxActiveBlocksPerMultiprocessor(&per_cu, (const void*)fwd_kernel, NWAVES * 64, LDS_BYTES) != hipSuccess || per_cu < 1) { fprintf(stderr, "kernel_launch: occupancy query says %d blocks per CU\n", per_cu); (void)hipGetLastError(); grid = -1; return; }
        grid = cus;
    }
    if (grid < 0) return;
    (void)hipMemsetAsync((char*)d_ws + WS_CTL, 0, CTL_ZERO_BYTES, stream);
    Args a{};
    for (int i = 0; i < 16; ++i) a.in[i] = (const float*)d_in[i];
    a.out = (float*)d_out; a.ws = (unsigned char*)d_ws;
#if MK_PER_PHASE
    for (int p = 0; p < NPH; ++p) { a.ph_lo = p; a.ph_hi = p + 1; hipLaunchKernelGGL(fwd_kernel, dim3(grid), dim3(NWAVES * 64), LDS_BYTES, stream, a); }
#else
    a.ph_lo = 0; a.ph_hi = NPH;
    hipLaunchKernelGGL(fwd_kernel, dim3(grid), dim3(NWAVES * 64), LDS_BYTES, stream, a);
#endif
}
```

Before: 1.520 ms.

## Fold PEER subkeys into query weights and fuse routing into GEMM epilogue

```diff
diff --git a/kernel.hip b/kernel.hip
--- a/kernel.hip
+++ b/kernel.hip
@@ -221,7 +221,8 @@
 constexpr int CW_WQ = 8192;
 
 constexpr int RING_BYTES = 131072;
-constexpr int LDSCTL_OFF = RING_BYTES, MISC_OFF = LDSCTL_OFF + 320;
+constexpr int LDSCTL_OFF = 143360, MISC_OFF = LDSCTL_OFF + 320;
+constexpr int SC_STRIDE = 260, SC_TAB_OFF = 135168;
 constexpr int LDS_BYTES = 147456;
 
 #define LAS __attribute__((address_space(3)))
@@ -332,21 +333,34 @@
 DI void p0_prologue(const P0Args& a, LAS unsigned char* lds, int vcu, int G, int wave, int lane, int tid) {
     LAS float* scr = (LAS float*)(lds + wave * 16384);
     const int gw = vcu * NWAVES + wave, NGW = G * NWAVES;
-    constexpr int I_IN = 16 * (NIN / 32), I_OUT = 16 * (D / 32), I_QKV = 16 * (NQKV / 32), I_O = I_OUT, I_PQ = 16 * (NPQ / 32);
-    constexpr int NITEMS = I_IN + I_OUT + I_QKV + I_O + 2 * I_PQ;
+    constexpr int I_IN = 16 * (NIN / 32), I_OUT = 16 * (D / 32), I_QKV = 16 * (NQKV / 32), I_O = I_OUT;
+    constexpr int NITEMS = I_IN + I_OUT + I_QKV + I_O;
     for (int it = gw; it < NITEMS; it += NGW) {
         int r = it;
         if (r < I_IN) { p0_transpose_item(a.w_in, D, NIN, a.WinT, scr, r, lane, a.conv_g, 0, 1.f); continue; } r -= I_IN;
         if (r < I_OUT) { p0_transpose_item(a.w_out, D, D, a.WoutT, scr, r, lane, nullptr, 0, 1.f); continue; } r -= I_OUT;
         if (r < I_QKV) { p0_transpose_item(a.w_qkv, D, NQKV, a.WqkvT, scr, r, lane, a.attn_g, 1024, QSCALE); continue; } r -= I_QKV;
-        if (r < I_O) { p0_transpose_item(a.w_o, D, D, a.WoT, scr, r, lane, nullptr, 0, 1.f); continue; } r -= I_O;
-        if (r < I_PQ) { p0_transpose_item(a.w_pq, D, NPQ, a.WpqT, scr, r, lane, a.ffn_g, 0, 1.f); continue; } r -= I_PQ;
-        p0_transpose_item(a.w_pq + (size_t)D * NPQ, D, NPQ, a.WpqT + (size_t)NPQ * D, scr, r, lane, a.ffn_g + D, 0, 1.f);
-    }
+        p0_transpose_item(a.w_o, D, D, a.WoT, scr, r, lane, nullptr, 0, 1.f);
+    }
+    { const int fr = lane & 15, fq = lane >> 4;
+      for (int task = gw; task < 2 * 16 * 8 * 16; task += NGW) { const int kc = task & 15, nt = (task >> 4) & 7, hp = (task >> 7) & 15, l = task >> 11;
+        const float* skp = a.subk + ((size_t)(l * 16 + hp) * 128 + nt * 16 + fr) * 128 + fq * 8;
+        bf16x8 bfr[4];
+#pragma unroll
+        for (int ks = 0; ks < 4; ++ks) { const f32x4 v0 = *(const f32x4*)(skp + ks * 32), v1 = *(const f32x4*)(skp + ks * 32 + 4);
+            v4u w; w.x = pk2(v0[0], v0[1]); w.y = pk2(v0[2], v0[3]); w.z = pk2(v1[0], v1[1]); w.w = pk2(v1[2], v1[3]); bfr[ks] = __builtin_bit_cast(bf16x8, w); }
+#pragma unroll 1
+        for (int kt = 0; kt < 4; ++kt) { const int k0 = kc * 64 + kt * 16;
+            const float* wp = a.w_pq + ((size_t)l * D + k0 + fr) * NPQ + hp * 128 + fq * 8;
+            f32x4 acc = {0.f, 0.f, 0.f, 0.f};
+#pragma unroll
+            for (int ks = 0; ks < 4; ++ks) { const f32x4 v0 = *(const f32x4*)(wp + ks * 32), v1 = *(const f32x4*)(wp + ks * 32 + 4);
+                v4u w; w.x = pk2(v0[0], v0[1]); w.y = pk2(v0[2], v0[3]); w.z = pk2(v1[0], v1[1]); w.w = pk2(v1[2], v1[3]);
+                acc = __builtin_amdgcn_mfma_f32_16x16x32_bf16(__builtin_bit_cast(bf16x8, w), bfr[ks], acc, 0, 0, 0); }
+            const f32x4 g = *(const f32x4*)(a.ffn_g + l * D + k0 + 4 * fq); acc = acc * g;
+            v2u o; o.x = pk2(acc[0], acc[1]); o.y = pk2(acc[2], acc[3]);
+            *(v2u*)(a.WpqT + ((size_t)l * NPQ + hp * 128 + nt * 16 + fr) * D + k0 + 4 * fq) = o; } } }
     const size_t gt = (size_t)vcu * (NWAVES * 64) + tid, NGT = (size_t)G * NWAVES * 64;
-    constexpr size_t C_SK = (size_t)2 * 8 * 2 * 128 * 128 / 8;
-    for (size_t c = gt; c < C_SK; c += NGT) { const f32x4 v0 = *(const f32x4*)(a.subk + c * 8), v1 = *(const f32x4*)(a.subk + c * 8 + 4);
-        v4u o; o.x = pk2(v0[0], v0[1]); o.y = pk2(v0[2], v0[3]); o.z = pk2(v1[0], v1[1]); o.w = pk2(v1[2], v1[3]); *(v4u*)(a.SKb + c * 8) = o; }
     { const size_t gwv = (size_t)gw, NB = (size_t)2 * NEXP * D / 2048;
       for (size_t blk = gwv; blk < 2 * NB; blk += (size_t)NGW) { const bool isv = blk >= NB; const size_t bb = isv ? blk - NB : blk; const int layer = (int)(bb / (NB / 2));
         const float* src = (isv ? a.pv : a.pu) + bb * 2048; unsigned char* dst = (isv ? a.V8 : a.U8) + bb * 2048;
@@ -419,38 +433,16 @@
     return (i & 15u) | (j << 4);
 }
 #define CE_DESC(a, b) do { const unsigned _hi = umax(a, b), _lo = umin(a, b); a = _hi; b = _lo; } while (0)
-DI void route_phase(const bf16* PQ, const bf16* SK, unsigned short* IDX, float* GATE, LAS unsigned char* lds, int vcu, int G, int wave, int lane, int tid) {
+DI void topk_group(const LAS float* SC, int srow0, int t0, int h, unsigned short* IDX, float* GATE, const LAS unsigned char* TAB, int lane) {
     const int fr = lane & 15, fq = lane >> 4;
-    LAS unsigned char* TAB = lds;
-    LAS unsigned char* SKL = lds + 256;
-    if (tid < 64) TAB[tid] = (unsigned char)(tid < 50 ? cand_ij(tid) : 0xff);
-    LAS unsigned* gcnt = (LAS unsigned*)(lds + 128);
-    constexpr int NITEM = (T / 128) * 8;
-    for (int item0 = vcu; item0 < NITEM; ) {
-        const int h = item0 & 7; int nrun = 0;
-        for (int it = item0; it < NITEM && (it & 7) == h; it += G) ++nrun;
-        __syncthreads();
-        for (int c = tid; c < 2 * 128 * 16; c += NWAVES * 64) { const int row = c >> 4, c16 = c & 15;
-            *(LAS v4u*)(SKL + row * 272 + c16 * 16) = *(const v4u*)(SK + (size_t)(h * 256 + row) * 128 + c16 * 8); }
-        if (tid == 0) *gcnt = 0u;
-        __syncthreads();
-      for (;;) {
-        unsigned grp = 0u; if (lane == 0) grp = __hip_atomic_fetch_add(gcnt, 1u, __ATOMIC_RELAXED, __HIP_MEMORY_SCOPE_WORKGROUP);
-        grp = (unsigned)__builtin_amdgcn_readfirstlane((int)grp);
-        if (grp >= (unsigned)(nrun * 8)) break;
-        const int tile = (item0 + (int)(grp >> 3) * G) >> 3, t0 = tile * 128 + (int)(grp & 7u) * 16;
         unsigned res[2][4];
 #pragma unroll
         for (int p = 0; p < 2; ++p) {
-            bf16x8 af[4];
-#pragma unroll
-            for (int ks = 0; ks < 4; ++ks) af[ks] = *(const bf16x8*)(PQ + (size_t)(t0 + fr) * NPQ + h * 256 + p * 128 + ks * 32 + fq * 8);
             f32x4 acc[8];
 #pragma unroll
-            for (int n = 0; n < 8; ++n) { acc[n] = (f32x4){0.f, 0.f, 0.f, 0.f};
-#pragma unroll
-                for (int ks = 0; ks < 4; ++ks) { const bf16x8 bfr = *(const LAS bf16x8*)(SKL + (p * 128 + n * 16 + fr) * 272 + ks * 64 + fq * 16);
-                    acc[n] = __builtin_amdgcn_mfma_f32_16x16x32_bf16(af[ks], bfr, acc[n], 0, 0, 0); } }
+            for (int n = 0; n < 8; ++n)
+#pragma unroll
+                for (int r = 0; r < 4; ++r) acc[n][r] = SC[(srow0 + 4 * fq + r) * SC_STRIDE + p * 128 + 16 * n + fr];
             unsigned L[4][8];
 #pragma unroll
             for (int r = 0; r < 4; ++r)
@@ -524,10 +516,40 @@
             const float ex = __builtin_amdgcn_exp2f((val - top) * LOG2E), sum = rowsum_f(ex);
             IDX[(size_t)t * 128 + h * 16 + fr] = (unsigned short)e; GATE[(size_t)t * 128 + h * 16 + fr] = ex / sum;
         }
-      }
-        item0 += nrun * G;
-    }
-}
+}
+struct EpiRoute {
+    static constexpr bool PERM = true, AFTER_DRAIN = true;
+    const float* ss; unsigned short* IDX; float* GATE;
+    DI void fused(pg8::f32x4 (&acc)[2][2][4][2], const pg8::Unit& u, int wr, int wc, int fr, int fq, LAS unsigned char* lds, int wid, int lane) const {
+        LAS float* SC = (LAS float*)lds; LAS unsigned char* TAB = lds + SC_TAB_OFF; LAS unsigned* gcnt = (LAS unsigned*)(lds + SC_TAB_OFF + 128);
+        const int tid = wid * 64 + lane;
+        if (tid < 64) TAB[tid] = (unsigned char)(tid < 50 ? cand_ij(tid) : 0xff);
+#pragma unroll
+        for (int ai = 0; ai < 2; ++ai) {
+            __syncthreads();
+#pragma unroll
+            for (int m = 0; m < 4; ++m) { const int row = wr * 64 + m * 16 + fr; const float rs = pg8::row_rstd(ss, u.pm * 256 + ai * 128 + row);
+#pragma unroll
+                for (int bj = 0; bj < 2; ++bj)
+#pragma unroll
+                    for (int n = 0; n < 2; ++n) *(LAS f32x4*)(SC + row * SC_STRIDE + bj * 128 + wc * 32 + 8 * fq + 4 * n) = acc[ai][bj][m][n] * rs; }
+            if (tid == 0) *gcnt = 0u;
+            __syncthreads();
+            for (;;) {
+                unsigned grp = 0u; if (lane == 0) grp = __hip_atomic_fetch_add(gcnt, 1u, __ATOMIC_RELAXED, __HIP_MEMORY_SCOPE_WORKGROUP);
+                grp = (unsigned)__builtin_amdgcn_readfirstlane((int)grp);
+                if (grp >= 8u) break;
+                topk_group(SC, (int)grp * 16, u.pm * 256 + ai * 128 + (int)grp * 16, u.pn, IDX, GATE, TAB, lane);
+            }
+        }
+        __syncthreads();
+    }
+};
+struct OneUnit { pg8::Unit u;
+    DI bool next(int i, pg8::Unit& o) const { if (i != 0) return false; o = u; return true; }
+    DI void a_ready(const pg8::Unit&) const {}
+    DI void done(const pg8::Unit&) const {}
+};
 
 DI float dot8(v4u x, v4u u, float acc) {
     acc += bf_lo(x.x) * bf_lo(u.x); acc += bf_hi(x.x) * bf_hi(u.x); acc += bf_lo(x.y) * bf_lo(u.y); acc += bf_hi(x.y) * bf_hi(u.y);
@@ -542,19 +564,19 @@
 DI f32x2 fp8hi(unsigned w) { return __builtin_amdgcn_cvt_pk_f32_fp8((int)w, true); }
 
 template <int CTRL> DI float dppf(float v) { return __uint_as_float(dppu<CTRL>(__float_as_uint(v))); }
-struct UTok { v4u xa, xb; v4u uw[16]; };
-DI void u_issue(UTok& S, const unsigned char* U8s, const unsigned short* IDX, const bf16* XB, int t, int s, int lane) {
+constexpr int XG = 8, XNG = T / XG;
+DI unsigned wave_ticket(unsigned* head, int lane) {
+    unsigned v = 0u; if (lane == 0) v = __hip_atomic_fetch_add(head, 1u, __ATOMIC_RELAXED, __HIP_MEMORY_SCOPE_AGENT);
+    return (unsigned)__builtin_amdgcn_readfirstlane((int)v);
+}
+struct USmall { int i0, i1; v4u xa, xb; };
+DI void u_small(USmall& S, const unsigned short* IDX, const bf16* XB, int t, int s, int lane) {
+    S.i0 = IDX[(size_t)t * 128 + lane]; S.i1 = IDX[(size_t)t * 128 + 64 + lane];
+    const v4u* xr = (const v4u*)(XB + (size_t)t * D + 128 * s + 16 * (lane & 7)); S.xa = xr[0]; S.xb = xr[1];
+}
+DI void u_token(USmall& SC, const v4u (&GC)[16], const USmall& SN, v4u (&GN)[16], const unsigned char* U8s, const unsigned short* IDX, const bf16* XB, float* HPs, int t, int t2, int s, int lane) {
     const int g = lane >> 3, k = lane & 7;
-    const int i0 = IDX[(size_t)t * 128 + lane], i1 = IDX[(size_t)t * 128 + 64 + lane];
-    const v4u* xr = (const v4u*)(XB + (size_t)t * D + 128 * s + 16 * k);
-    S.xa = xr[0]; S.xb = xr[1];
-#pragma unroll
-    for (int i = 0; i < 16; ++i) { const unsigned idx = (unsigned)__builtin_amdgcn_ds_bpermute((8 * (i & 7) + g) * 4, i < 8 ? i0 : i1);
-        S.uw[i] = *(const v4u*)(U8s + (idx * 1024u + 16u * (unsigned)k)); }
-}
-DI void u_compute(const UTok& S, float* HPs, int t, int lane) {
-    const int g = lane >> 3, k = lane & 7;
-    const v4u xa = S.xa, xb = S.xb;
+    const v4u xa = SC.xa, xb = SC.xb;
     float xv[16];
     xv[0] = bf_lo(xa.x); xv[1] = bf_hi(xa.x); xv[2] = bf_lo(xa.y); xv[3] = bf_hi(xa.y); xv[4] = bf_lo(xa.z); xv[5] = bf_hi(xa.z); xv[6] = bf_lo(xa.w); xv[7] = bf_hi(xa.w);
     xv[8] = bf_lo(xb.x); xv[9] = bf_hi(xb.x); xv[10] = bf_lo(xb.y); xv[11] = bf_hi(xb.y); xv[12] = bf_lo(xb.z); xv[13] = bf_hi(xb.z); xv[14] = bf_lo(xb.w); xv[15] = bf_hi(xb.w);
@@ -570,11 +592,16 @@
 #pragma unroll
         for (int e = 0; e < 4; ++e) { const int qi = (int)__builtin_rintf(xv[4 * q + e] * qs); w |= ((unsigned)qi & 0xffu) << (8 * e); }
         xq[q] = w; }
+    u_small(SC, IDX, XB, t2, s, lane);
     int p[16];
 #pragma unroll
-    for (int i = 0; i < 16; ++i) { int a0 = __builtin_amdgcn_sdot4((int)xq[0], (int)S.uw[i][0], 0, false), a1 = __builtin_amdgcn_sdot4((int)xq[1], (int)S.uw[i][1], 0, false);
-        a0 = __builtin_amdgcn_sdot4((int)xq[2], (int)S.uw[i][2], a0, false); a1 = __builtin_amdgcn_sdot4((int)xq[3], (int)S.uw[i][3], a1, false);
-        p[i] = a0 + a1; }
+    for (int i = 0; i < 16; ++i) {
+        const unsigned idx = (unsigned)__builtin_amdgcn_ds_bpermute((8 * (i & 7) + g) * 4, i < 8 ? SN.i0 : SN.i1);
+        GN[i] = *(const v4u*)(U8s + (idx * 1024u + 16u * (unsigned)k));
+        int a0 = __builtin_amdgcn_sdot4((int)xq[0], (int)GC[i][0], 0, false), a1 = __builtin_amdgcn_sdot4((int)xq[1], (int)GC[i][1], 0, false);
+        a0 = __builtin_amdgcn_sdot4((int)xq[2], (int)GC[i][2], a0, false); a1 = __builtin_amdgcn_sdot4((int)xq[3], (int)GC[i][3], a1, false);
+        p[i] = a0 + a1;
+        __builtin_amdgcn_sched_barrier(0); }
     const bool h4 = k >= 4, h1 = k & 1, h2 = k & 2;
     int q8[8], q4[4], q2[2];
 #pragma unroll
@@ -586,50 +613,49 @@
     const int ib = (h4 ? 8 : 0) + (h1 ? 4 : 0) + (h2 ? 2 : 0);
     HPs[(size_t)t * 128 + 8 * ib + g] = (float)q2[0] * dq; HPs[(size_t)t * 128 + 8 * ib + 8 + g] = (float)q2[1] * dq;
 }
-struct VTok { v4u vw[16]; float av[16]; };
-DI void v_issue(VTok& S, const unsigned char* V8s, const unsigned short* IDX, const float* A, int t, int lane) {
+struct VSmall { int i0, i1; float a0, a1; f32x2 xo; };
+DI void v_small(VSmall& S, const unsigned short* IDX, const float* A, const float* xf, int t, int s, int lane) {
+    S.i0 = IDX[(size_t)t * 128 + lane]; S.i1 = IDX[(size_t)t * 128 + 64 + lane]; S.a0 = A[(size_t)t * 128 + lane]; S.a1 = A[(size_t)t * 128 + 64 + lane];
+    S.xo = *(const f32x2*)(xf + (size_t)t * D + 128 * s + 16 * (lane & 7) + ((lane & 8) ? 8 : 0) + ((lane & 16) ? 4 : 0) + ((lane & 32) ? 2 : 0));
+}
+template <bool FINAL>
+DI void v_token(VSmall& SC, const v4u (&GC)[16], const VSmall& SN, v4u (&GN)[16], const unsigned char* V8s, const unsigned short* IDX, const float* A, float* xf, bf16* XB, float* ss_out,
+                int t, int t2, int s, int lane) {
     const int g = lane >> 3, k = lane & 7;
-    const int i0 = IDX[(size_t)t * 128 + lane], i1 = IDX[(size_t)t * 128 + 64 + lane];
-    const float a0 = A[(size_t)t * 128 + lane], a1 = A[(size_t)t * 128 + 64 + lane];
-#pragma unroll
-    for (int i = 0; i < 16; ++i) { const int ad = (8 * (i & 7) + g) * 4; const int idx = __builtin_amdgcn_ds_bpermute(ad, i < 8 ? i0 : i1);
-        S.av[i] = __uint_as_float((unsigned)__builtin_amdgcn_ds_bpermute(ad, (int)__float_as_uint(i < 8 ? a0 : a1)));
-        S.vw[i] = *(const v4u*)(V8s + ((unsigned)idx * 1024u + 16u * (unsigned)k)); }
-}
-template <bool FINAL>
-DI void v_compute(const VTok& S, float* xf, bf16* XB, float* ss_out, int t, int s, int lane) {
-    const int k = lane & 7;
     const bool b3 = lane & 8, b4 = lane & 16, b5 = lane & 32;
+    float av[16];
+#pragma unroll
+    for (int i = 0; i < 16; ++i) av[i] = __uint_as_float((unsigned)__builtin_amdgcn_ds_bpermute((8 * (i & 7) + g) * 4, (int)__float_as_uint(i < 8 ? SC.a0 : SC.a1)));
+    f32x2 o = SC.xo;
+    v_small(SC, IDX, A, xf, t2, s, lane);
+    f32x2 acc[8];
+#pragma unroll
+    for (int i = 0; i < 8; ++i) acc[i] = (f32x2){0.f, 0.f};
+#pragma unroll
+    for (int i = 0; i < 16; ++i) {
+        const unsigned idx = (unsigned)__builtin_amdgcn_ds_bpermute((8 * (i & 7) + g) * 4, i < 8 ? SN.i0 : SN.i1);
+        GN[i] = *(const v4u*)(V8s + (idx * 1024u + 16u * (unsigned)k));
+        const f32x2 a2 = {av[i], av[i]};
+#pragma unroll
+        for (int q = 0; q < 4; ++q) { acc[2 * q] = __builtin_elementwise_fma(a2, fp8lo(GC[i][q]), acc[2 * q]); acc[2 * q + 1] = __builtin_elementwise_fma(a2, fp8hi(GC[i][q]), acc[2 * q + 1]); }
+        __builtin_amdgcn_sched_barrier(0); }
+    float v[16];
+#pragma unroll
+    for (int i = 0; i < 8; ++i) { v[2 * i] = acc[i].x; v[2 * i + 1] = acc[i].y; }
+    float v8[8], v4[4], v2[2];
+#pragma unroll
+    for (int j = 0; j < 8; ++j) { const float keep = b3 ? v[8 + j] : v[j], send = b3 ? v[j] : v[8 + j]; v8[j] = keep + __shfl_xor(send, 8); }
+#pragma unroll
+    for (int j = 0; j < 4; ++j) { const float keep = b4 ? v8[4 + j] : v8[j], send = b4 ? v8[j] : v8[4 + j]; v4[j] = keep + __shfl_xor(send, 16); }
+#pragma unroll
+    for (int j = 0; j < 2; ++j) { const float keep = b5 ? v4[2 + j] : v4[j], send = b5 ? v4[j] : v4[2 + j]; v2[j] = keep + __shfl_xor(send, 32); }
     const int col = 128 * s + 16 * k + (b3 ? 8 : 0) + (b4 ? 4 : 0) + (b5 ? 2 : 0);
     float* xo = xf + (size_t)t * D + col;
-    f32x2 o = *(const f32x2*)xo;
-    f32x2 acc[8];
-#pragma unroll
-    for (int i = 0; i < 8; ++i) acc[i] = (f32x2){0.f, 0.f};
-#pragma unroll
-    for (int i = 0; i < 16; ++i) { const f32x2 a2 = {S.av[i], S.av[i]};
-#pragma unroll
-        for (int q = 0; q < 4; ++q) { acc[2 * q] = __builtin_elementwise_fma(a2, fp8lo(S.vw[i][q]), acc[2 * q]); acc[2 * q + 1] = __builtin_elementwise_fma(a2, fp8hi(S.vw[i][q]), acc[2 * q + 1]); } }
-    float v[16];
-#pragma unroll
-    for (int i = 0; i < 8; ++i) { v[2 * i] = acc[i].x; v[2 * i + 1] = acc[i].y; }
-    float v8[8], v4[4], v2[2];
-#pragma unroll
-    for (int j = 0; j < 8; ++j) { const float keep = b3 ? v[8 + j] : v[j], send = b3 ? v[j] : v[8 + j]; v8[j] = keep + __shfl_xor(send, 8); }
-#pragma unroll
-    for (int j = 0; j < 4; ++j) { const float keep = b4 ? v8[4 + j] : v8[j], send = b4 ? v8[j] : v8[4 + j]; v4[j] = keep + __shfl_xor(send, 16); }
-#pragma unroll
-    for (int j = 0; j < 2; ++j) { const float keep = b5 ? v4[2 + j] : v4[j], send = b5 ? v4[j] : v4[2 + j]; v2[j] = keep + __shfl_xor(send, 32); }
     o.x += v2[0]; o.y += v2[1];
     *(f32x2*)xo = o;
     if (!FINAL) *(unsigned*)(XB + (size_t)t * D + col) = pk2(o.x, o.y);
     const float sq = wave_sum(o.x * o.x + o.y * o.y);
     if (lane == 0) ss_out[(size_t)t * 16 + s] = sq;
-}
-constexpr int XG = 8, XNG = T / XG;
-DI unsigned wave_ticket(unsigned* head, int lane) {
-    unsigned v = 0u; if (lane == 0) v = __hip_atomic_fetch_add(head, 1u, __ATOMIC_RELAXED, __HIP_MEMORY_SCOPE_AGENT);
-    return (unsigned)__builtin_amdgcn_readfirstlane((int)v);
 }
 template <int PASS, bool FINAL>
 DI void sliced_pass(const unsigned char* TAB, const unsigned short* IDX, const bf16* XBc, bf16* XBw, float* HP, const float* A, float* xf, float* ss_out,
@@ -644,27 +670,39 @@
     const int nds = slot[1] ? 1 : 8;
 #pragma unroll 1
     for (int ds = 0; ds < nds; ++ds) { const int s = (own + ds) & 7;
-        unsigned* head = heads + 64 * s; const unsigned char* Ts = TAB + 128 * s;
+        unsigned* head = heads + 64 * s; const unsigned char* Ts = TAB + 128 * s; float* HPs = HP + (size_t)s * T * 128;
         unsigned tk = wave_ticket(head, lane);
         if (tk >= (unsigned)XNG) continue;
-        int t0 = (int)tk * XG;
-        if (PASS == 0) { float* HPs = HP + (size_t)s * T * 128;
-            UTok P, Q; u_issue(P, Ts, IDX, XBc, t0, s, lane);
-            for (;;) { const unsigned nxt = wave_ticket(head, lane); int nt0 = 0;
+        unsigned nxt = wave_ticket(head, lane);
+#define TOK_AT(dj) ((j + (dj) < XG) ? (int)tk * XG + j + (dj) : (nxt < (unsigned)XNG ? (int)nxt * XG + j + (dj) - XG : (int)tk * XG + XG - 1))
+        int j = 0;
+        if (PASS == 0) {
+            USmall S0, S1; v4u G0[16], G1[16];
+            u_small(S0, IDX, XBc, (int)tk * XG, s, lane); u_small(S1, IDX, XBc, (int)tk * XG + 1, s, lane);
+            { const int g = lane >> 3, k = lane & 7;
+#pragma unroll
+              for (int i = 0; i < 16; ++i) { const unsigned idx = (unsigned)__builtin_amdgcn_ds_bpermute((8 * (i & 7) + g) * 4, i < 8 ? S0.i0 : S0.i1); G0[i] = *(const v4u*)(Ts + (idx * 1024u + 16u * (unsigned)k)); } }
+            for (;;) {
 #pragma unroll 1
-                for (int j = 0; j < XG; j += 2) { u_issue(Q, Ts, IDX, XBc, t0 + j + 1, s, lane); u_compute(P, HPs, t0 + j, lane);
-                    if (j + 2 < XG) u_issue(P, Ts, IDX, XBc, t0 + j + 2, s, lane); else { nt0 = (int)nxt * XG; if (nxt < (unsigned)XNG) u_issue(P, Ts, IDX, XBc, nt0, s, lane); }
-                    u_compute(Q, HPs, t0 + j + 1, lane); }
-                if (nxt >= (unsigned)XNG) break; t0 = nt0; }
+                for (j = 0; j < XG; j += 2) {
+                    u_token(S0, G0, S1, G1, Ts, IDX, XBc, HPs, (int)tk * XG + j, TOK_AT(2), s, lane);
+                    { const int jj = j; j = jj + 1; const int t3 = TOK_AT(2); j = jj; u_token(S1, G1, S0, G0, Ts, IDX, XBc, HPs, (int)tk * XG + j + 1, t3, s, lane); } }
+                if (nxt >= (unsigned)XNG) break; tk = nxt; nxt = wave_ticket(head, lane); }
         } else {
-            VTok P, Q; v_issue(P, Ts, IDX, A, t0, lane);
-            for (;;) { const unsigned nxt = wave_ticket(head, lane); int nt0 = 0;
+            VSmall S0, S1; v4u G0[16], G1[16];
+            v_small(S0, IDX, A, xf, (int)tk * XG, s, lane); v_small(S1, IDX, A, xf, (int)tk * XG + 1, s, lane);
+            { const int g = lane >> 3, k = lane & 7;
+#pragma unroll
+              for (int i = 0; i < 16; ++i) { const unsigned idx = (unsigned)__builtin_amdgcn_ds_bpermute((8 * (i & 7) + g) * 4, i < 8 ? S0.i0 : S0.i1); G0[i] = *(const v4u*)(Ts + (idx * 1024u + 16u * (unsigned)k)); } }
+            for (;;) {
 #pragma unroll 1
-                for (int j = 0; j < XG; j += 2) { v_issue(Q, Ts, IDX, A, t0 + j + 1, lane); v_compute<FINAL>(P, xf, XBw, ss_out, t0 + j, s, lane);
-                    if (j + 2 < XG) v_issue(P, Ts, IDX, A, t0 + j + 2, lane); else { nt0 = (int)nxt * XG; if (nxt < (unsigned)XNG) v_issue(P, Ts, IDX, A, nt0, lane); }
-                    v_compute<FINAL>(Q, xf, XBw, ss_out, t0 + j + 1, s, lane); }
-                if (nxt >= (unsigned)XNG) break; t0 = nt0; }
-        } }
+                for (j = 0; j < XG; j += 2) {
+                    v_token<FINAL>(S0, G0, S1, G1, Ts, IDX, A, xf, XBw, ss_out, (int)tk * XG + j, TOK_AT(2), s, lane);
+                    { const int jj = j; j = jj + 1; const int t3 = TOK_AT(2); j = jj; v_token<FINAL>(S1, G1, S0, G0, Ts, IDX, A, xf, XBw, ss_out, (int)tk * XG + j + 1, t3, s, lane); } }
+                if (nxt >= (unsigned)XNG) break; tk = nxt; nxt = wave_ticket(head, lane); }
+        }
+#undef TOK_AT
+    }
 }
 DI void reduce_phase(const float* HP, const float* GATE, const float* ss_in, float* A, int vcu, int G, int tid) {
     const size_t gt = (size_t)vcu * (NWAVES * 64) + tid, NGT = (size_t)G * NWAVES * 64;
@@ -825,14 +863,11 @@
         pg8::gemm_phase<pg8::EpiResid, pg8::StaticOrder, true, true>(lds, g, S, E);
     }
     SEAM(3);
-    if (IN(4)) REPS(4) {
-        pg8::Gemm g{XB, WpqT, T, NPQ, D}; pg8::StaticOrder S; S.init(T, NPQ, G, bx);
-        pg8::EpiBf16RS E{PQ, NPQ, NPQ / 256, nullptr, nullptr, 0, SS1};
-        pg8::gemm_phase<pg8::EpiBf16RS, pg8::StaticOrder, true, true>(lds, g, S, E);
+    if (IN(4)) {
+        pg8::Gemm g{XB, WpqT, T, NPQ, D}; pg8::StaticOrder S; S.init(T, NPQ, G, bx); EpiRoute E{SS1, IDX, GATE}; pg8::Unit uu;
+        for (int i = 0; S.next(i, uu); ++i) { OneUnit O{uu}; pg8::gemm_phase<EpiRoute, OneUnit, false, true>(lds, g, O, E); }
     }
     SEAM(4);
-    if (IN(5)) REPS(5) route_phase(PQ, SKb, IDX, GATE, lds, vcu, G, wave, lane, tid);
-    SEAM(5);
     if (IN(6)) sliced_pass<0, false>(U8, IDX, XB, XB, HP, AA, out, SS2, ctl + CW_WQ + 64 * 0, ctl + CW_BAR, MISC + 12, wave, lane, tid);
     SEAM(6);
     if (IN(7)) reduce_phase(HP, GATE, SS1, AA, vcu, G, tid);
@@ -853,14 +888,11 @@
         pg8::gemm_phase<pg8::EpiResid, pg8::StaticOrder, true, true>(lds, g, S, E);
     }
     SEAM(11);
-    if (IN(12)) REPS(12) {
-        pg8::Gemm g{XB, WpqT + (size_t)NPQ * D, T, NPQ, D}; pg8::StaticOrder S; S.init(T, NPQ, G, bx);
-        pg8::EpiBf16RS E{PQ, NPQ, NPQ / 256, nullptr, nullptr, 0, SS3};
-        pg8::gemm_phase<pg8::EpiBf16RS, pg8::StaticOrder, true, true>(lds, g, S, E);
+    if (IN(12)) {
+        pg8::Gemm g{XB, WpqT + (size_t)NPQ * D, T, NPQ, D}; pg8::StaticOrder S; S.init(T, NPQ, G, bx); EpiRoute E{SS3, IDX, GATE}; pg8::Unit uu;
+        for (int i = 0; S.next(i, uu); ++i) { OneUnit O{uu}; pg8::gemm_phase<EpiRoute, OneUnit, false, true>(lds, g, O, E); }
     }
     SEAM(12);
-    if (IN(13)) REPS(13) route_phase(PQ, SKb + (size_t)8 * 2 * 128 * 128, IDX, GATE, lds, vcu, G, wave, lane, tid);
-    SEAM(13);
     if (IN(14)) sliced_pass<0, true>(U8 + (size_t)NEXP * D, IDX, XB, XB, HP, AA, out, SS4, ctl + CW_WQ + 64 * 16, ctl + CW_BAR, MISC + 12, wave, lane, tid);
     SEAM(14);
     if (IN(15)) reduce_phase(HP, GATE, SS3, AA, vcu, G, tid);
```

Result: faster. 1.456 ms (-4.2%).
